# Performance work log

Measured on AMD Instinct MI355X. Metric: run time of the kernel, lower is better.

The kernel has to match this reference:

```python
"""One inference step of a 4-layer hybrid decoder trunk (interleaved sliding-window GQA with
attention sinks and a short gated convolution mixer, each followed by a PEER product-key
expert-retrieval channel mixer), run for a prompt group and a sample group with shared weights.

Inputs
  x_prompt     (BATCH, SEQ, D_MODEL)            new sequences, positions 0..SEQ-1
  x_sample     (DEC_BATCH, DEC_SEQ, D_MODEL)    new tokens at positions PAST_LEN..PAST_LEN+DEC_SEQ-1
  cache_k      (N_ATTN_LAYERS, DEC_BATCH, min(WINDOW, PAST_LEN), N_KV_HEADS, HEAD_DIM)  window key buffer
  cache_v      (N_ATTN_LAYERS, DEC_BATCH, min(WINDOW, PAST_LEN), N_KV_HEADS, HEAD_DIM)  window value buffer
  state_conv   (N_CONV_LAYERS, DEC_BATCH, CONV_W - 1, D_CONV)  last gated conv-input rows
  then the weights.

Output tuple
  y_prompt            (BATCH, SEQ, D_MODEL)
  y_sample            (DEC_BATCH, DEC_SEQ, D_MODEL)
  new_k_prompt        (N_ATTN_LAYERS, BATCH, min(WINDOW, SEQ), N_KV_HEADS, HEAD_DIM)
  new_v_prompt        (N_ATTN_LAYERS, BATCH, min(WINDOW, SEQ), N_KV_HEADS, HEAD_DIM)
  new_conv_prompt     (N_CONV_LAYERS, BATCH, CONV_W - 1, D_CONV)
  new_k_sample        (N_ATTN_LAYERS, DEC_BATCH, min(WINDOW, PAST_LEN), N_KV_HEADS, HEAD_DIM)
  new_v_sample        (N_ATTN_LAYERS, DEC_BATCH, min(WINDOW, PAST_LEN), N_KV_HEADS, HEAD_DIM)
  new_conv_sample     (N_CONV_LAYERS, DEC_BATCH, CONV_W - 1, D_CONV)
Window buffers hold the last min(WINDOW, len) key/value rows; conv buffers the last CONV_W-1 conv-input rows.
"""
import math
import jax, jax.numpy as jnp
from jax import lax

D_MODEL = 1024
BATCH = 4
SEQ = 4096
DEPTH = 4
DEC_BATCH = 128
DEC_SEQ = 4
PAST_LEN = 8192

N_MIXERS = 2
N_ATTN_LAYERS = (DEPTH + 1) // 2
N_CONV_LAYERS = DEPTH // 2
HEAD_DIM = 64
N_HEADS = D_MODEL // HEAD_DIM
N_KV_HEADS = 4
GROUP = N_HEADS // N_KV_HEADS
QKV_DIM = (N_HEADS + 2 * N_KV_HEADS) * HEAD_DIM
WINDOW = 128
BLOCK = 128
ATTN_SCALE = HEAD_DIM ** -0.5
NEG = -1e30
NUM_BUCKETS = 32
MAX_DISTANCE = 128
D_CONV = D_MODEL
CONV_W = 3
N_KEYS = 128
N_EXPERTS = N_KEYS * N_KEYS
PEER_HEADS = 8
D_KEY = 256
D_KEY_HALF = D_KEY // 2
PEER_TOPK = 16
PEER_CHUNK = 256
EPS = 1e-6


def rmsnorm(x, g):
    xf = x.astype(jnp.float32)
    y = xf * lax.rsqrt(jnp.mean(xf * xf, axis=-1, keepdims=True) + EPS)
    return (y * g.astype(jnp.float32)).astype(x.dtype)


def t5_bucket(dist):
    n = jnp.maximum(dist, 0)
    max_exact = NUM_BUCKETS // 2
    nf = jnp.maximum(n, 1).astype(jnp.float32)
    large = max_exact + (jnp.log(nf / max_exact) / math.log(MAX_DISTANCE / max_exact)
                         * (NUM_BUCKETS - max_exact)).astype(jnp.int32)
    large = jnp.minimum(large, NUM_BUCKETS - 1)
    return jnp.where(n < max_exact, n, large)


def rel_pos_bias(dist, rel_bias):
    return jnp.transpose(jnp.take(rel_bias, t5_bucket(dist), axis=0), (2, 0, 1))


def qkv_split(xn, w_qkv):
    B, T, _ = xn.shape
    qkv = xn @ w_qkv
    hq = N_HEADS * HEAD_DIM
    hk = N_KV_HEADS * HEAD_DIM
    q = qkv[..., :hq].reshape(B, T, N_HEADS, HEAD_DIM)
    k = qkv[..., hq:hq + hk].reshape(B, T, N_KV_HEADS, HEAD_DIM)
    v = qkv[..., hq + hk:].reshape(B, T, N_KV_HEADS, HEAD_DIM)
    return q, k, v


def window_attention(q, k, v, bias, mask, sinks):
    B, N, Q, _, _ = q.shape
    C = k.shape[2]
    qg = q.reshape(B, N, Q, N_KV_HEADS, GROUP, HEAD_DIM)
    s = jnp.einsum('bnqhgd,bnchd->bnhgqc', qg, k, preferred_element_type=jnp.float32) * ATTN_SCALE
    s = s + bias.reshape(N_KV_HEADS, GROUP, Q, C).astype(jnp.float32)
    s = jnp.where(mask[None, :, None, None], s, NEG)
    sink = sinks.reshape(N_KV_HEADS, GROUP).astype(jnp.float32)[:, :, None, None]
    m = jnp.maximum(jnp.max(s, axis=-1, keepdims=True), sink)
    p = jnp.exp(s - m)
    p = p / (jnp.sum(p, axis=-1, keepdims=True) + jnp.exp(sink - m))
    o = jnp.einsum('bnhgqc,bnchd->bnqhgd', p, v.astype(jnp.float32))
    return o.reshape(B, N, Q, N_HEADS * HEAD_DIM).astype(q.dtype)


def swa_prompt(xn, w_qkv, sinks, w_o, rel_bias):
    B, S, _ = xn.shape
    nb = S // BLOCK
    q, k, v = qkv_split(xn, w_qkv)
    pad = jnp.zeros((B, BLOCK, N_KV_HEADS, HEAD_DIM), k.dtype)
    def band(t):
        prev = jnp.concatenate([pad, t], axis=1)[:, :S].reshape(B, nb, BLOCK, N_KV_HEADS, HEAD_DIM)
        return jnp.concatenate([prev, t.reshape(B, nb, BLOCK, N_KV_HEADS, HEAD_DIM)], axis=2)
    kb, vb = band(k), band(v)
    r = jnp.arange(BLOCK, dtype=jnp.int32)
    c = jnp.arange(2 * BLOCK, dtype=jnp.int32)
    dist = r[:, None] - c[None, :] + BLOCK
    kpos = (jnp.arange(nb, dtype=jnp.int32)[:, None] - 1) * BLOCK + c[None, :]
    mask = ((dist >= 0) & (dist < WINDOW))[None] & (kpos >= 0)[:, None, :]
    o = window_attention(q.reshape(B, nb, BLOCK, N_HEADS, HEAD_DIM), kb, vb,
                         rel_pos_bias(dist, rel_bias), mask, sinks)
    out = o.reshape(B, S, N_HEADS * HEAD_DIM) @ w_o
    rows = min(WINDOW, S)
    return out, k[:, S - rows:], v[:, S - rows:]


def swa_sample(xn, cache_k, cache_v, w_qkv, sinks, w_o, rel_bias):
    B, T, _ = xn.shape
    W = cache_k.shape[1]
    q, k, v = qkv_split(xn, w_qkv)
    kc = jnp.concatenate([cache_k.astype(k.dtype), k], axis=1)
    vc = jnp.concatenate([cache_v.astype(v.dtype), v], axis=1)
    j = jnp.arange(T, dtype=jnp.int32)
    c = jnp.arange(W + T, dtype=jnp.int32)
    dist = j[:, None] + W - c[None, :]
    mask = ((dist >= 0) & (dist < WINDOW))[None]
    o = window_attention(q[:, None], kc[:, None], vc[:, None], rel_pos_bias(dist, rel_bias), mask, sinks)
    out = o.reshape(B, T, N_HEADS * HEAD_DIM) @ w_o
    return out, kc[:, -W:], vc[:, -W:]


def short_conv(xn, buf, w_in, w_conv, w_out):
    T = xn.shape[1]
    bch = xn @ w_in
    b_gate = bch[..., :D_CONV]
    c_gate = bch[..., D_CONV:2 * D_CONV]
    h = bch[..., 2 * D_CONV:]
    u = c_gate * h
    up = jnp.concatenate([buf.astype(u.dtype), u], axis=1)
    y = sum(w_conv[i] * up[:, i:i + T] for i in range(CONV_W))
    return (b_gate * y) @ w_out, up[:, -(CONV_W - 1):]


def peer(xn, w_q, sub_keys, u_tab, v_tab):
    shp = xn.shape
    x2 = xn.reshape(-1, D_MODEL)
    T = x2.shape[0]
    n_chunks = -(-T // PEER_CHUNK)
    xp = jnp.pad(x2, ((0, n_chunks * PEER_CHUNK - T), (0, 0))).reshape(n_chunks, PEER_CHUNK, D_MODEL)

    def one(xc):
        q = (xc @ w_q).reshape(PEER_CHUNK, PEER_HEADS, 2, D_KEY_HALF)
        s = jnp.einsum('thpd,hpkd->thpk', q, sub_keys)
        sv, si = lax.top_k(s, PEER_TOPK)
        cand = (sv[:, :, 0, :, None] + sv[:, :, 1, None, :]).reshape(PEER_CHUNK, PEER_HEADS, -1)
        cidx = (si[:, :, 0, :, None] * N_KEYS + si[:, :, 1, None, :]).reshape(PEER_CHUNK, PEER_HEADS, -1)
        best, pos = lax.top_k(cand, PEER_TOPK)
        idx = jnp.take_along_axis(cidx, pos, axis=-1)
        g = jax.nn.softmax(best.astype(jnp.float32), axis=-1).astype(xc.dtype)
        u = jnp.take(u_tab, idx, axis=0)
        act = jax.nn.gelu(jnp.einsum('td,thkd->thk', xc, u), approximate=False)
        v = jnp.take(v_tab, idx, axis=0)
        return jnp.einsum('thk,thkd->td', g * act, v)

    y = lax.map(one, xp).reshape(-1, D_MODEL)[:T]
    return y.reshape(shp)


def setup_inputs(seed: int = 0) -> dict:
    key = jax.random.key(seed)
    ks = jax.random.split(key, 20)
    n = jax.random.normal
    f32 = jnp.float32
    win_rows = min(WINDOW, PAST_LEN)
    return {
        "x_prompt": n(ks[0], (BATCH, SEQ, D_MODEL), f32),
        "x_sample": n(ks[1], (DEC_BATCH, DEC_SEQ, D_MODEL), f32),
        "cache_k": n(ks[2], (N_ATTN_LAYERS, DEC_BATCH, win_rows, N_KV_HEADS, HEAD_DIM), f32),
        "cache_v": n(ks[3], (N_ATTN_LAYERS, DEC_BATCH, win_rows, N_KV_HEADS, HEAD_DIM), f32),
        "state_conv": n(ks[4], (N_CONV_LAYERS, DEC_BATCH, CONV_W - 1, D_CONV), f32),
        "norm_mix_g": 1.0 + 0.02 * n(ks[5], (DEPTH, D_MODEL), f32),
        "norm_ffn_g": 1.0 + 0.02 * n(ks[6], (DEPTH, D_MODEL), f32),
        "norm_final_g": 1.0 + 0.02 * n(ks[7], (D_MODEL,), f32),
        "rel_bias": 0.5 * n(ks[8], (NUM_BUCKETS, N_HEADS), f32),
        "attn_w_qkv": n(ks[9], (N_ATTN_LAYERS, D_MODEL, QKV_DIM), f32) * D_MODEL ** -0.5,
        "attn_sinks": n(ks[10], (N_ATTN_LAYERS, N_HEADS), f32),
        "attn_w_o": n(ks[11], (N_ATTN_LAYERS, N_HEADS * HEAD_DIM, D_MODEL), f32) * (N_HEADS * HEAD_DIM) ** -0.5,
        "conv_w_in": n(ks[12], (N_CONV_LAYERS, D_MODEL, 3 * D_CONV), f32) * D_MODEL ** -0.5,
        "conv_w": n(ks[13], (N_CONV_LAYERS, CONV_W, D_CONV), f32) * CONV_W ** -0.5,
        "conv_w_out": n(ks[14], (N_CONV_LAYERS, D_CONV, D_MODEL), f32) * D_CONV ** -0.5,
        "peer_w_q": n(ks[15], (DEPTH, D_MODEL, PEER_HEADS * D_KEY), f32) * D_MODEL ** -0.5,
        "peer_sub_keys": n(ks[16], (DEPTH, PEER_HEADS, 2, N_KEYS, D_KEY_HALF), f32) * D_KEY_HALF ** -0.5,
        "peer_u": n(ks[17], (DEPTH, N_EXPERTS, D_MODEL), f32) * D_MODEL ** -0.5,
        "peer_v": n(ks[18], (DEPTH, N_EXPERTS, D_MODEL), f32) * (PEER_HEADS * PEER_TOPK) ** -0.5,
    }


def reference(x_prompt, x_sample, cache_k, cache_v, state_conv, norm_mix_g, norm_ffn_g, norm_final_g,
              rel_bias, attn_w_qkv, attn_sinks, attn_w_o, conv_w_in, conv_w, conv_w_out,
              peer_w_q, peer_sub_keys, peer_u, peer_v):
    hp, hs = x_prompt, x_sample
    kp_l, vp_l, cp_l, ks_l, vs_l, cs_l = [], [], [], [], [], []
    for i in range(DEPTH):
        j = i // N_MIXERS
        g = norm_mix_g[i]
        if i % N_MIXERS == 0:
            mp, kp, vp = swa_prompt(rmsnorm(hp, g), attn_w_qkv[j], attn_sinks[j], attn_w_o[j], rel_bias)
            ms, kn, vn = swa_sample(rmsnorm(hs, g), cache_k[j], cache_v[j], attn_w_qkv[j],
                                    attn_sinks[j], attn_w_o[j], rel_bias)
            kp_l.append(kp); vp_l.append(vp); ks_l.append(kn); vs_l.append(vn)
        else:
            zero_buf = jnp.zeros((hp.shape[0], CONV_W - 1, D_CONV), hp.dtype)
            mp, cp = short_conv(rmsnorm(hp, g), zero_buf, conv_w_in[j], conv_w[j], conv_w_out[j])
            ms, cn = short_conv(rmsnorm(hs, g), state_conv[j], conv_w_in[j], conv_w[j], conv_w_out[j])
            cp_l.append(cp); cs_l.append(cn)
        hp = hp + mp
        hs = hs + ms
        gf = norm_ffn_g[i]
        hp = hp + peer(rmsnorm(hp, gf), peer_w_q[i], peer_sub_keys[i], peer_u[i], peer_v[i])
        hs = hs + peer(rmsnorm(hs, gf), peer_w_q[i], peer_sub_keys[i], peer_u[i], peer_v[i])
    y_prompt = rmsnorm(hp, norm_final_g)
    y_sample = rmsnorm(hs, norm_final_g)
    return (y_prompt, y_sample,
            jnp.stack(kp_l), jnp.stack(vp_l), jnp.stack(cp_l),
            jnp.stack(ks_l), jnp.stack(vs_l), jnp.stack(cs_l))
```

## Files before the change

kernel.hip:

```cpp
#include <hip/hip_runtime.h>
#include <hip/hip_cooperative_groups.h>
#include <cstdio>
namespace cg = cooperative_groups;

typedef unsigned short bf16_t;
typedef short bf16x8 __attribute__((ext_vector_type(8)));
typedef float f32x4 __attribute__((ext_vector_type(4)));
typedef float f32x2 __attribute__((ext_vector_type(2)));
typedef unsigned u32x4 __attribute__((ext_vector_type(4)));
typedef unsigned u32x2 __attribute__((ext_vector_type(2)));
typedef int i32x8 __attribute__((ext_vector_type(8)));
typedef int i32x2 __attribute__((ext_vector_type(2)));

#ifndef XPROBE
#define XPROBE 0
#endif
#ifndef DUPMASK
#define DUPMASK 0
#endif
#ifndef ONE_LAUNCH
#define ONE_LAUNCH 1
#define PEER_KEY_SCALE 1048576.0f
#define CVT_QKV_UNITS 512
#endif

constexpr int TP = 16384, TS = 512, T = TP + TS;
constexpr int NTHREADS = 512;
constexpr int LDS_BYTES = 163840;
constexpr int NPHASES = 30;
constexpr float EPS = 1e-6f;
constexpr long O_YP = 0, O_YS = 16777216, O_KP = 17301504, O_VP = 17563648, O_CP = 17825792, O_KS = 17842176, O_VS = 26230784, O_CS = 34619392;

constexpr size_t al256(size_t x) { return (x + 255) & ~(size_t)255; }
constexpr size_t WS_H = 0;
constexpr size_t WS_HB = WS_H + al256((size_t)T * 1024 * 4);
constexpr size_t WS_SSQ = WS_HB + al256((size_t)T * 1024 * 2);
constexpr size_t WS_Q = WS_SSQ + al256((size_t)T * 16 * 4);
constexpr size_t WS_K = WS_Q + al256((size_t)T * 1024 * 2);
constexpr size_t WS_V = WS_K + al256((size_t)T * 256 * 2);
constexpr size_t WS_O = WS_V + al256((size_t)T * 256 * 2);
constexpr size_t WS_BG = WS_O + al256((size_t)T * 1024 * 2);
constexpr size_t WS_UB = WS_BG + al256((size_t)T * 1024 * 2);
constexpr size_t WS_SELI = WS_UB + al256((size_t)T * 1024 * 2);
constexpr size_t WS_SELG = WS_SELI + al256((size_t)T * 128 * 4);
constexpr size_t WS_SELSU = WS_SELG + al256((size_t)T * 128 * 4);
constexpr size_t WS_WQKV = WS_SELSU + al256((size_t)T * 128 * 4);
constexpr size_t WS_WO = WS_WQKV + al256((size_t)2 * 1536 * 1024 * 2);
constexpr size_t WS_WIN = WS_WO + al256((size_t)2 * 1024 * 1024 * 2);
constexpr size_t WS_WOUT = WS_WIN + al256((size_t)2 * 3072 * 1024 * 2);
constexpr size_t WS_WQ = WS_WOUT + al256((size_t)2 * 1024 * 1024 * 2);
constexpr size_t WS_SUBK = WS_WQ + al256((size_t)4 * 2048 * 1024 * 2);
constexpr size_t WS_PART = WS_SUBK + al256((size_t)4 * 8 * 2 * 128 * 128 * 2);
constexpr size_t WS_BAR = WS_PART + al256((size_t)T * 8 * 128 * 4);
constexpr size_t WS_DMY = WS_BAR + al256(16384);
constexpr size_t WS_U8 = WS_DMY + al256((size_t)T * 1024 * 4 + (size_t)T * 1024 * 2 + (size_t)T * 16 * 4 + (size_t)T * 128 * 4 + 4096);
constexpr size_t WS_V8 = WS_U8 + al256((size_t)4 * 16384 * 1024);
constexpr size_t WS_SU = WS_V8 + al256((size_t)4 * 16384 * 1024);
constexpr size_t WS_SV = WS_SU + al256((size_t)4 * 16384 * 4);
constexpr size_t WS_END = WS_SV + al256((size_t)4 * 16384 * 4);

struct Params {
    const float *x_prompt, *x_sample, *cache_k, *cache_v, *state_conv, *g_mix, *g_ffn, *g_final, *rel_bias, *w_qkv, *sinks, *w_o, *w_in, *conv_w, *w_out, *w_q, *sub_keys, *peer_u, *peer_v;
    float* out;
    unsigned char* ws;
    int phase_lo, phase_hi;
    __device__ __forceinline__ float* h() const { return (float*)(ws + WS_H); }
    __device__ __forceinline__ bf16_t* hb() const { return (bf16_t*)(ws + WS_HB); }
    __device__ __forceinline__ float* ssq() const { return (float*)(ws + WS_SSQ); }
    __device__ __forceinline__ bf16_t* q() const { return (bf16_t*)(ws + WS_Q); }
    __device__ __forceinline__ bf16_t* k() const { return (bf16_t*)(ws + WS_K); }
    __device__ __forceinline__ bf16_t* v() const { return (bf16_t*)(ws + WS_V); }
    __device__ __forceinline__ bf16_t* o() const { return (bf16_t*)(ws + WS_O); }
    __device__ __forceinline__ bf16_t* bg() const { return (bf16_t*)(ws + WS_BG); }
    __device__ __forceinline__ bf16_t* ub() const { return (bf16_t*)(ws + WS_UB); }
    __device__ __forceinline__ int* sel_idx() const { return (int*)(ws + WS_SELI); }
    __device__ __forceinline__ float* sel_g() const { return (float*)(ws + WS_SELG); }
    __device__ __forceinline__ float* sel_su() const { return (float*)(ws + WS_SELSU); }
    __device__ __forceinline__ bf16_t* wqkv_t() const { return (bf16_t*)(ws + WS_WQKV); }
    __device__ __forceinline__ bf16_t* wo_t() const { return (bf16_t*)(ws + WS_WO); }
    __device__ __forceinline__ bf16_t* win_t() const { return (bf16_t*)(ws + WS_WIN); }
    __device__ __forceinline__ bf16_t* wout_t() const { return (bf16_t*)(ws + WS_WOUT); }
    __device__ __forceinline__ bf16_t* wq_t() const { return (bf16_t*)(ws + WS_WQ); }
    __device__ __forceinline__ bf16_t* subk() const { return (bf16_t*)(ws + WS_SUBK); }
    __device__ __forceinline__ float* part() const { return (float*)(ws + WS_PART); }
    __device__ __forceinline__ unsigned* bar() const { return (unsigned*)(ws + WS_BAR); }
    __device__ __forceinline__ float* dmy() const { return (float*)(ws + WS_DMY); }
    __device__ __forceinline__ unsigned char* u8() const { return ws + WS_U8; }
    __device__ __forceinline__ unsigned char* v8() const { return ws + WS_V8; }
    __device__ __forceinline__ float* su() const { return (float*)(ws + WS_SU); }
    __device__ __forceinline__ float* sv() const { return (float*)(ws + WS_SV); }
};

__device__ const unsigned char kBucket[128] = {0,1,2,3,4,5,6,7,8,9,10,11,12,13,14,15,16,16,16,17,17,18,18,18,19,19,19,20,20,20,20,21,21,21,21,22,22,22,22,22,23,23,23,23,23,23,24,24,24,24,24,24,25,25,25,25,25,25,25,26,26,26,26,26,26,26,26,27,27,27,27,27,27,27,27,27,27,28,28,28,28,28,28,28,28,28,28,29,29,29,29,29,29,29,29,29,29,29,29,30,30,30,30,30,30,30,30,30,30,30,30,30,30,31,31,31,31,31,31,31,31,31,31,31,31,31,31,31};

__device__ __forceinline__ unsigned pk_bf16(float lo, float hi) { unsigned r; asm("v_cvt_pk_bf16_f32 %0, %1, %2" : "=v"(r) : "v"(lo), "v"(hi)); return r; }
__device__ __forceinline__ bf16_t f2bf(float x) { return (bf16_t)(pk_bf16(x, 0.f) & 0xffffu); }
__device__ __forceinline__ float bf2f(unsigned b) { return __uint_as_float(b << 16); }
__device__ __forceinline__ float bflo(unsigned w) { return __uint_as_float(w << 16); }
__device__ __forceinline__ float bfhi(unsigned w) { return __uint_as_float(w & 0xffff0000u); }
__device__ __forceinline__ void wg_barrier() { asm volatile("" ::: "memory"); __builtin_amdgcn_s_barrier(); asm volatile("" ::: "memory"); }
__device__ __forceinline__ void lds_barrier() { asm volatile("s_waitcnt lgkmcnt(0)" ::: "memory"); __builtin_amdgcn_s_barrier(); asm volatile("" ::: "memory"); }
__device__ __forceinline__ void full_barrier() { asm volatile("s_waitcnt vmcnt(0) lgkmcnt(0)" ::: "memory"); __builtin_amdgcn_s_barrier(); asm volatile("" ::: "memory"); }

__device__ __forceinline__ int lane_id() { int l; asm volatile("v_mbcnt_lo_u32_b32 %0, -1, 0\n\tv_mbcnt_hi_u32_b32 %0, -1, %0" : "=v"(l)); return l; }
__device__ __forceinline__ int opaque_tid(int wv) { int t = (wv << 6) | lane_id(); asm volatile("" : "+v"(t)); return t; }
template <int CTRL> __device__ __forceinline__ float dpp_f(float v) { return __int_as_float(__builtin_amdgcn_update_dpp(0, __float_as_int(v), CTRL, 0xf, 0xf, true)); }
__device__ __forceinline__ float row16_sum(float v) {
    v += dpp_f<0xB1>(v);
    v += dpp_f<0x4E>(v);
    v += dpp_f<0x141>(v);
    v += dpp_f<0x140>(v);
    return v;
}
__device__ __forceinline__ float wave_sum(float v) {
    v = row16_sum(v);
    v += __shfl_xor(v, 16); v += __shfl_xor(v, 32);
    return v;
}

__device__ __forceinline__ int lds_byte(int r, int c) { int st = (r >> 4) * 2 + (c >> 5), rr = r & 15, cc = c & 31, ob = rr * 64 + cc * 2; return st * 1024 + (ob ^ (((ob >> 9) & 1) << 5)); }
__device__ __forceinline__ void stage_rc(int b, int& R, int& C) { int st = b / 1024, sb = b % 1024, swz = sb ^ (((sb >> 9) & 1) << 5); R = (st >> 1) * 16 + swz / 64; C = (st & 1) * 32 + (swz % 64) / 2; }

__device__ __forceinline__ int perm32(int rho) { const int n = rho >> 4, i = rho & 15; return 8 * (i >> 2) + 4 * n + (i & 3); }
__device__ __forceinline__ void stage_half(const bf16_t* G, long row0, int ld, int col0, unsigned char* dst, int tid) {
#pragma unroll
    for (int i = 0; i < 2; ++i) {
        int b = tid * 16 + i * 8192; int R, C; stage_rc(b, R, C);
        __builtin_amdgcn_global_load_lds((const unsigned*)(G + (row0 + R) * ld + col0 + C), (unsigned*)(dst + b), 16, 0, 0);
    }
}

__device__ __forceinline__ void stage_offsets(int tid, int ld, unsigned (&voff)[2]) {
#pragma unroll
    for (int i = 0; i < 2; ++i) { int b = tid * 16 + i * 8192; int R, C; stage_rc(b, R, C); voff[i] = (unsigned)(R * ld + C) * 2u; }
}
__device__ __forceinline__ void stage_half_u(const bf16_t* ubase, const unsigned (&voff)[2], unsigned char* dst, int tid) {
#pragma unroll
    for (int i = 0; i < 2; ++i)
        __builtin_amdgcn_global_load_lds((const unsigned*)((const unsigned char*)ubase + voff[i]), (unsigned*)(dst + tid * 16 + i * 8192), 16, 0, 0);
}

__device__ __forceinline__ f32x4 mfma16(bf16x8 a, bf16x8 b, f32x4 c) { return __builtin_amdgcn_mfma_f32_16x16x32_bf16(a, b, c, 0, 0, 0); }

__device__ __forceinline__ float row_rstd(const float* ssq, long row) {
    const f32x4* p = (const f32x4*)(ssq + (unsigned)(row * 16));
    f32x4 a = p[0], b = p[1], c = p[2], d = p[3];
    float s = ((a[0] + a[1]) + (a[2] + a[3])) + ((b[0] + b[1]) + (b[2] + b[3])) + ((c[0] + c[1]) + (c[2] + c[3])) + ((d[0] + d[1]) + (d[2] + d[3]));
    return rsqrtf(s * (1.0f / 1024.0f) + EPS);
}
__device__ __forceinline__ f32x4 row_ssq_q(const float* ssq, long row, int fq) { return *(const f32x4*)(ssq + (unsigned)(row * 16 + 4 * fq)); }
__device__ __forceinline__ float row_rstd_q(const f32x4 a) {
    float s = (a[0] + a[1]) + (a[2] + a[3]);
    { const auto sw = __builtin_amdgcn_permlane16_swap(__float_as_uint(s), __float_as_uint(s), false, false); const unsigned s0 = sw[0], s1 = sw[1]; s = __uint_as_float(s0) + __uint_as_float(s1); }
    { const auto sw = __builtin_amdgcn_permlane32_swap(__float_as_uint(s), __float_as_uint(s), false, false); const unsigned s0 = sw[0], s1 = sw[1]; s = __uint_as_float(s0) + __uint_as_float(s1); }
    return rsqrtf(s * (1.0f / 1024.0f) + EPS);
}

template <int NBH> struct GemmCfg;
template <> struct GemmCfg<1> { static constexpr int MR = 2, NR = 4; };
template <> struct GemmCfg<2> { static constexpr int MR = 4, NR = 4; };

template <int NBH>
__device__ __forceinline__ void gemm_kloop(const int tid, const bf16_t* A, long arow0, const bf16_t* Bt, long brow0, unsigned char* lds, f32x4 (&acc)[GemmCfg<NBH>::MR][GemmCfg<NBH>::NR]) {
    constexpr int MR = GemmCfg<NBH>::MR, NR = GemmCfg<NBH>::NR;
    constexpr int SS = (1 + NBH) * 16384, NS = NBH == 1 ? 4 : 3, NL = 2 * (1 + NBH);
    const int wid = tid >> 6, lane = tid & 63, fr = lane & 15, fq = lane >> 4;
    int arow, bhalf, brow;
    if (NBH == 1) { arow = 32 * (wid >> 1); bhalf = 0; brow = 64 * (wid & 1); }
    else { arow = 64 * (wid >> 2); bhalf = (wid & 3) >> 1; brow = 64 * (wid & 1); }
#pragma unroll
    for (int m = 0; m < MR; ++m)
#pragma unroll
        for (int n = 0; n < NR; ++n) acc[m][n] = (f32x4){0.f, 0.f, 0.f, 0.f};
    unsigned voff[2]; stage_offsets(tid, 1024, voff);
    auto issue = [&](int kt) {
        unsigned char* base = lds + (kt % NS) * SS;
        stage_half_u(A + (arow0 * 1024 + kt * 64), voff, base, tid);
#pragma unroll
        for (int hb = 0; hb < NBH; ++hb) stage_half_u(Bt + ((brow0 + 128 * hb) * 1024 + kt * 64), voff, base + 16384 * (1 + hb), tid);
    };
#pragma unroll
    for (int kt = 0; kt < NS - 1; ++kt) issue(kt);
#pragma unroll
    for (int t = 0; t < 16; ++t) {
        constexpr int dummy = 0; (void)dummy;
        const int younger = (15 - t) < (NS - 2) ? (15 - t) : (NS - 2);
        if (younger * NL == 12) asm volatile("s_waitcnt vmcnt(12)" ::: "memory");
        else if (younger * NL == 8) asm volatile("s_waitcnt vmcnt(8)" ::: "memory");
        else if (younger * NL == 6) asm volatile("s_waitcnt vmcnt(6)" ::: "memory");
        else if (younger * NL == 4) asm volatile("s_waitcnt vmcnt(4)" ::: "memory");
        else asm volatile("s_waitcnt vmcnt(0)" ::: "memory");
        wg_barrier();
        if (t + NS - 1 < 16) issue(t + NS - 1);
        const unsigned char* Ab = lds + (t % NS) * SS;
        const unsigned char* Bb = Ab + 16384 * (1 + bhalf);
#pragma unroll
        for (int k = 0; k < 2; ++k) {
            bf16x8 a[MR], b[NR];
#pragma unroll
            for (int m = 0; m < MR; ++m) a[m] = *(const bf16x8*)(Ab + lds_byte(arow + 16 * m + fr, 32 * k + 8 * fq));
#pragma unroll
            for (int n = 0; n < NR; ++n) b[n] = *(const bf16x8*)(Bb + lds_byte(brow + 16 * n + fr, 32 * k + 8 * fq));
#pragma unroll
            for (int m = 0; m < MR; ++m)
#pragma unroll
                for (int n = 0; n < NR; ++n) acc[m][n] = mfma16(b[n], a[m], acc[m][n]);
        }
    }
    lds_barrier();
}

struct TileDesc { const float* W; int ldw, k0, n0; bf16_t* out; const float* gs; float hasg; int mode; };
__device__ __forceinline__ TileDesc tile_desc(const Params& p, int u) {
    TileDesc d; int v = u;
    if (v < 768) { int l = v / 384, r = v % 384; d = TileDesc{p.w_qkv + (long)l * 1024 * 1536, 1536, (r / 24) * 64, (r % 24) * 64, p.wqkv_t() + (long)l * 1536 * 1024, p.g_mix + (2 * l) * 1024, 1.f, 0}; return d; }
    v -= 768;
    if (v < 512) { int l = v / 256, r = v % 256; d = TileDesc{p.w_o + (long)l * 1024 * 1024, 1024, (r / 16) * 64, (r % 16) * 64, p.wo_t() + (long)l * 1024 * 1024, p.g_mix, 0.f, 0}; return d; }
    v -= 512;
    if (v < 1536) { int l = v / 768, r = v % 768; d = TileDesc{p.w_in + (long)l * 1024 * 3072, 3072, (r / 48) * 64, (r % 48) * 64, p.win_t() + (long)l * 3072 * 1024, p.g_mix + (2 * l + 1) * 1024, 1.f, 1}; return d; }
    v -= 1536;
    if (v < 512) { int l = v / 256, r = v % 256; d = TileDesc{p.w_out + (long)l * 1024 * 1024, 1024, (r / 16) * 64, (r % 16) * 64, p.wout_t() + (long)l * 1024 * 1024, p.g_mix, 0.f, 0}; return d; }
    v -= 512;
    { int l = v / 512, r = v % 512; d = TileDesc{p.w_q + (long)l * 1024 * 2048, 2048, (r / 32) * 64, (r % 32) * 64, p.wq_t() + (long)l * 2048 * 1024, p.g_ffn + l * 1024, 1.f, 0}; return d; }
}
__device__ __forceinline__ void tile_load(const int tid, const TileDesc& d, f32x4 (&x)[2]) {
#pragma unroll
    for (int i = 0; i < 2; ++i) { const int idx = tid + 512 * i, k = idx >> 4, n4 = idx & 15; x[i] = __builtin_nontemporal_load((const f32x4*)(d.W + (long)(d.k0 + k) * d.ldw + d.n0 + n4 * 4)); }
}
__device__ __forceinline__ void tile_finish(const int tid, const TileDesc& d, const f32x4 (&x)[2], float* tile) {
#pragma unroll
    for (int i = 0; i < 2; ++i) { const int idx = tid + 512 * i, k = idx >> 4, n4 = idx & 15; *(f32x4*)(tile + k * 68 + n4 * 4) = x[i]; }
    __syncthreads();
    const int nl = tid & 63, kq = tid >> 6;
    const f32x4 g0 = *(const f32x4*)(d.gs + d.k0 + 8 * kq), g1 = *(const f32x4*)(d.gs + d.k0 + 8 * kq + 4);
    float v[8];
#pragma unroll
    for (int i = 0; i < 8; ++i) { const float g = (i < 4 ? g0[i] : g1[i - 4]) * d.hasg + (1.0f - d.hasg); v[i] = tile[(8 * kq + i) * 68 + nl] * g; }
    const int n = d.n0 + nl; int orow = n;
    if (d.mode == 1 && n >= 1024) { const int ch = (n - 1024) & 1023; const int isH = (n >= 2048); orow = 1024 + 8 * (ch >> 2) + 4 * isH + (ch & 3); }
    u32x4 w; w.x = pk_bf16(v[0], v[1]); w.y = pk_bf16(v[2], v[3]); w.z = pk_bf16(v[4], v[5]); w.w = pk_bf16(v[6], v[7]);
    *(u32x4*)(d.out + (long)orow * 1024 + d.k0 + 8 * kq) = w;
    __syncthreads();
}

__device__ __forceinline__ void convert_tables(const Params& p, const int wid, const int lane, const int layer, const int first, const int stride, const int lo, const int hi) {
    for (int u = lo + first; u < hi; u += stride) {
        f32x4 x[4][4];
#pragma unroll
        for (int q = 0; q < 4; ++q) {
            const int r = (u * 8 + wid) * 4 + q; const int tbl = r >> 14; const long rr = (long)layer * 16384 + (r & 16383);
            const float* src = (tbl ? p.peer_v : p.peer_u) + rr * 1024;
#pragma unroll
            for (int i = 0; i < 4; ++i) x[q][i] = __builtin_nontemporal_load((const f32x4*)(src + 256 * i + 4 * lane));
        }
#pragma unroll
        for (int q = 0; q < 4; ++q) {
            const int r = (u * 8 + wid) * 4 + q; const int tbl = r >> 14; const long rr = (long)layer * 16384 + (r & 16383);
            float am = 0.f;
#pragma unroll
            for (int i = 0; i < 4; ++i) am = fmaxf(am, fmaxf(fmaxf(fabsf(x[q][i][0]), fabsf(x[q][i][1])), fmaxf(fabsf(x[q][i][2]), fabsf(x[q][i][3]))));
#pragma unroll
            for (int o = 32; o >= 1; o >>= 1) am = fmaxf(am, __shfl_xor(am, o));
            const float inv = am > 0.f ? 416.0f / am : 0.f; const float sc = am > 0.f ? am / 416.0f : 1.0f;
            u32x4 w;
#pragma unroll
            for (int i = 0; i < 4; ++i) { int t0 = __builtin_amdgcn_cvt_pk_fp8_f32(x[q][i][0] * inv, x[q][i][1] * inv, 0, false); t0 = __builtin_amdgcn_cvt_pk_fp8_f32(x[q][i][2] * inv, x[q][i][3] * inv, t0, true); w[i] = (unsigned)t0; }
            *(u32x4*)((tbl ? p.v8() : p.u8()) + (((rr >> 14) * 8 + (lane >> 3)) * 16384 + (rr & 16383)) * 128 + 16 * (lane & 7)) = w;
            if (lane == 0) (tbl ? p.sv() : p.su())[rr] = sc;
        }
    }
}

__device__ __forceinline__ void prep_phase(const int wv, const Params& p, unsigned char* lds) {
    asm volatile("; ==== PHASE prep");
    const int tid = opaque_tid(wv), wid = tid >> 6, lane = tid & 63;
    const int G = gridDim.x; int B = blockIdx.x; asm volatile("" : "+s"(B));
    float* tile = (float*)lds;
    if (B < 5376) {
        TileDesc dc = tile_desc(p, B); f32x4 xc[2]; tile_load(tid, dc, xc);
        for (int u = B; u < 5376; u += G) {
            const int un = u + G < 5376 ? u + G : u;
            const TileDesc dn = tile_desc(p, un); f32x4 xn[2]; tile_load(tid, dn, xn);
            tile_finish(tid, dc, xc, tile);
            dc = dn; xc[0] = xn[0]; xc[1] = xn[1];
        }
    }
    for (int u = B; u < 256; u += G) {
        long e = (long)u * 4096 + tid * 8;
        f32x4 a = __builtin_nontemporal_load((const f32x4*)(p.sub_keys + e)), b = __builtin_nontemporal_load((const f32x4*)(p.sub_keys + e + 4));
        a = a * PEER_KEY_SCALE; b = b * PEER_KEY_SCALE;
        u32x4 w; w.x = pk_bf16(a[0], a[1]); w.y = pk_bf16(a[2], a[3]); w.z = pk_bf16(b[0], b[1]); w.w = pk_bf16(b[2], b[3]);
        *(u32x4*)(p.subk() + e) = w;
    }
    convert_tables(p, wid, lane, 0, B, G, ((G & 7) == 0 && (48 % (G >> 3)) != 0) ? CVT_QKV_UNITS : 0, 1024);
    for (int u = B; u < T / 32; u += G) {
        f32x4 x[4][4];
#pragma unroll
        for (int q = 0; q < 4; ++q) {
            const long t = (long)(u * 8 + wid) * 4 + q;
            const float* src = t < TP ? p.x_prompt + t * 1024 : p.x_sample + (t - TP) * 1024;
#pragma unroll
            for (int i = 0; i < 4; ++i) x[q][i] = __builtin_nontemporal_load((const f32x4*)(src + 256 * i + 4 * lane));
        }
#pragma unroll
        for (int q = 0; q < 4; ++q) {
            const long t = (long)(u * 8 + wid) * 4 + q;
            float ss = 0.f;
#pragma unroll
            for (int i = 0; i < 4; ++i) {
                const f32x4 xv = x[q][i];
                u32x2 w; w.x = pk_bf16(xv[0], xv[1]); w.y = pk_bf16(xv[2], xv[3]);
                *(u32x2*)(p.hb() + t * 1024 + 256 * i + 4 * lane) = w;
                ss += (xv[0] * xv[0] + xv[1] * xv[1]) + (xv[2] * xv[2] + xv[3] * xv[3]);
            }
            ss = wave_sum(ss);
            if (lane < 16) p.ssq()[t * 16 + lane] = lane == 0 ? ss : 0.f;
        }
    }
}

#define LAS __attribute__((address_space(3)))
template <class Epi>
__device__ __forceinline__ void gemm256_units(const int tid, LAS unsigned char* lds, const bf16_t* A, const bf16_t* Bt, const int nN, const int u0, const int G, const int nunits, const Epi& E) {
    constexpr int K = 1024, BK = 64, HALF = 128, HTB = HALF * BK * 2, nt = K / BK;
    const int wid = __builtin_amdgcn_readfirstlane(tid >> 6), lane = tid & 63, wr = wid >> 2, wc = wid & 3, fr = lane & 15, fq = lane >> 4;
    int u = u0;
    if (u >= nunits) return;
    unsigned voff[2], voffB[2];
#pragma unroll
    for (int i = 0; i < 2; ++i) { int R, C; stage_rc(tid * 16 + i * 8192, R, C); const int Rb = Epi::PERM ? ((R & ~31) + perm32(R & 31)) : R;
        voff[i] = (unsigned)(R * K + C) * 2u; voffB[i] = (unsigned)(Rb * K + C) * 2u; }
    const size_t kstep = (size_t)(BK * 2), hstep = (size_t)HALF * K * 2, tstep = 2 * hstep;
    const unsigned ldsw = (unsigned)wid * 1024u;
    const int aoff = lds_byte(wr * 64 + fr, fq * 8), boff = lds_byte(wc * 32 + fr, fq * 8);
#define PG8_SA(b, h) (((b) * 2 + (h)) * HTB)
#define PG8_SB(b, h) ((4 + (b) * 2 + (h)) * HTB)
#define PG8_STAGE_V(bufoff, gbase, vo) do { _Pragma("unroll") for (int _i = 0; _i < 2; ++_i) \
        __builtin_amdgcn_global_load_lds((const unsigned*)((const char*)(gbase) + (vo)[_i]), (LAS unsigned*)(lds + (bufoff) + ldsw + _i * 8192), 16, 0, 0); } while (0)
#define PG8_STAGE(bufoff, gbase) PG8_STAGE_V(bufoff, gbase, voff)
#define PG8_STAGEB(bufoff, gbase) PG8_STAGE_V(bufoff, gbase, voffB)
#define PG8_LDA(dst, b, h) do { _Pragma("unroll") for (int m = 0; m < 4; ++m) _Pragma("unroll") for (int k = 0; k < 2; ++k) dst[m][k] = *(const LAS bf16x8*)(lds + PG8_SA(b, h) + aoff + m * 2048 + k * 1024); } while (0)
#define PG8_LDB(dst, b, h) do { _Pragma("unroll") for (int n = 0; n < 2; ++n) _Pragma("unroll") for (int k = 0; k < 2; ++k) dst[n][k] = *(const LAS bf16x8*)(lds + PG8_SB(b, h) + boff + n * 2048 + k * 1024); } while (0)
#define PG8_MMA(ai, bj, At, Bt_) do { __builtin_amdgcn_s_setprio(1); _Pragma("unroll") for (int m = 0; m < 4; ++m) _Pragma("unroll") for (int n = 0; n < 2; ++n) _Pragma("unroll") for (int k = 0; k < 2; ++k) \
        acc[ai][bj][m][n] = __builtin_amdgcn_mfma_f32_16x16x32_bf16(Bt_[n][k], At[m][k], acc[ai][bj][m][n], 0, 0, 0); __builtin_amdgcn_s_setprio(0); } while (0)
#define PG8_WAIT_V(n) asm volatile("s_waitcnt vmcnt(" #n ")" ::: "memory")
#define PG8_WAIT_L(n) asm volatile("s_waitcnt lgkmcnt(" #n ")" ::: "memory")
#define PG8_BAR __builtin_amdgcn_s_barrier()
#define PG8_SCHED __builtin_amdgcn_sched_barrier(0)
    f32x4 acc[2][2][4][2];
#pragma unroll
    for (int a_ = 0; a_ < 2; ++a_)
#pragma unroll
        for (int b_ = 0; b_ < 2; ++b_)
#pragma unroll
            for (int m = 0; m < 4; ++m)
#pragma unroll
                for (int n = 0; n < 2; ++n) acc[a_][b_][m][n] = (f32x4){0.f, 0.f, 0.f, 0.f};
    bf16x8 At[4][2], B0[2][2], B1[2][2];
    int pm = u / nN, pn = u - pm * nN;
    const char* cA = (const char*)A + (size_t)pm * tstep; const char* cB = (const char*)Bt + (size_t)pn * tstep;
    PG8_STAGEB(PG8_SB(0, 0), cB); PG8_STAGE(PG8_SA(0, 0), cA); PG8_STAGEB(PG8_SB(0, 1), cB + hstep); PG8_STAGE(PG8_SA(0, 1), cA + hstep);
    if (wr == 1) PG8_BAR;
    PG8_WAIT_V(4); PG8_BAR;
    PG8_STAGEB(PG8_SB(1, 0), cB + kstep); PG8_STAGE(PG8_SA(1, 0), cA + kstep); PG8_STAGEB(PG8_SB(1, 1), cB + hstep + kstep);
    PG8_WAIT_V(6); PG8_BAR;
    for (;;) {
        const int un = u + G; const bool has_next = un < nunits;
        const int npm = has_next ? un / nN : pm, npn = has_next ? un - npm * nN : pn;
        const char* nA = (const char*)A + (size_t)npm * tstep; const char* nB = (const char*)Bt + (size_t)npn * tstep;
        for (int t = 0; t < nt; t += 2) {
            const bool last = (t == nt - 2);
            const char* a1 = cA + (size_t)(t + 1) * kstep;
            const char* a2 = last ? nA : cA + (size_t)(t + 2) * kstep; const char* b2 = last ? nB : cB + (size_t)(t + 2) * kstep;
            const char* a3 = a2 + kstep; const char* b3 = b2 + kstep;
            PG8_LDB(B0, 0, 0); PG8_SCHED; PG8_LDA(At, 0, 0); PG8_STAGE(PG8_SA(1, 1), a1 + hstep);
            PG8_WAIT_L(8); PG8_BAR; PG8_WAIT_L(0); PG8_MMA(0, 0, At, B0); PG8_BAR; PG8_SCHED;
            PG8_LDB(B1, 0, 1); PG8_STAGEB(PG8_SB(0, 0), b2);
            PG8_BAR; PG8_WAIT_L(0); PG8_MMA(0, 1, At, B1); PG8_BAR;
            PG8_LDA(At, 0, 1); PG8_STAGE(PG8_SA(0, 0), a2);
            PG8_BAR; PG8_WAIT_L(0); PG8_MMA(1, 0, At, B0); PG8_BAR; PG8_SCHED;
            PG8_STAGEB(PG8_SB(0, 1), b2 + hstep);
            PG8_WAIT_V(6); PG8_BAR; PG8_MMA(1, 1, At, B1); PG8_BAR;
            PG8_LDB(B0, 1, 0); PG8_SCHED; PG8_LDA(At, 1, 0); PG8_STAGE(PG8_SA(0, 1), a2 + hstep);
            PG8_WAIT_L(8); PG8_BAR; PG8_WAIT_L(0); PG8_MMA(0, 0, At, B0); PG8_BAR; PG8_SCHED;
            PG8_LDB(B1, 1, 1); PG8_STAGEB(PG8_SB(1, 0), b3);
            PG8_BAR; PG8_WAIT_L(0); PG8_MMA(0, 1, At, B1); PG8_BAR;
            PG8_LDA(At, 1, 1); PG8_STAGE(PG8_SA(1, 0), a3);
            PG8_BAR; PG8_WAIT_L(0); PG8_MMA(1, 0, At, B0); PG8_BAR; PG8_SCHED;
            PG8_STAGEB(PG8_SB(1, 1), b3 + hstep);
            PG8_WAIT_V(6); PG8_BAR; PG8_MMA(1, 1, At, B1); PG8_BAR;
        }
        if constexpr (!Epi::AFTER_DRAIN) E.tile(acc, pm, pn, wr, wc, fr, fq);
        if (!has_next) break;
#pragma unroll
        for (int a_ = 0; a_ < 2; ++a_)
#pragma unroll
            for (int b_ = 0; b_ < 2; ++b_)
#pragma unroll
                for (int m = 0; m < 4; ++m)
#pragma unroll
                    for (int n = 0; n < 2; ++n) acc[a_][b_][m][n] = (f32x4){0.f, 0.f, 0.f, 0.f};
        u = un; pm = npm; pn = npn; cA = nA; cB = nB;
    }
    PG8_WAIT_V(0);
    if (wr == 0) PG8_BAR;
    PG8_BAR;
    if constexpr (Epi::AFTER_DRAIN) E.tile(acc, pm, pn, wr, wc, fr, fq);
#undef PG8_SA
#undef PG8_SB
#undef PG8_STAGE
#undef PG8_STAGEB
#undef PG8_STAGE_V
#undef PG8_LDA
#undef PG8_LDB
#undef PG8_MMA
#undef PG8_WAIT_V
#undef PG8_WAIT_L
#undef PG8_BAR
#undef PG8_SCHED
}

template <class Epi> struct RowEpi {
    static constexpr bool AFTER_DRAIN = false, PERM = true;
    const Epi& E;
    __device__ __forceinline__ void tile(f32x4 (&acc)[2][2][4][2], int pm, int pn, int wr, int wc, int fr, int fq) const {
#pragma unroll
        for (int ai = 0; ai < 2; ++ai) {
            typename Epi::Ctx ctx[4];
#pragma unroll
            for (int m = 0; m < 4; ++m) {
                const long row = (long)pm * 256 + ai * 128 + wr * 64 + m * 16 + fr;
                E.row_fetch(ctx[m], row, fq);
#pragma unroll
                for (int bj = 0; bj < 2; ++bj) E.preload(ctx[m], bj, row, pn * 256 + bj * 128 + wc * 32 + 8 * fq);
            }
#pragma unroll
            for (int m = 0; m < 4; ++m) E.row_begin(ctx[m], (long)pm * 256 + ai * 128 + wr * 64 + m * 16 + fr, fq);
#pragma unroll
            for (int m = 0; m < 4; ++m) {
                const long row = (long)pm * 256 + ai * 128 + wr * 64 + m * 16 + fr;
#pragma unroll
                for (int bj = 0; bj < 2; ++bj) E.pair8(ctx[m], bj, row, pn * 256 + bj * 128 + wc * 32 + 8 * fq, acc[ai][bj][m][0], acc[ai][bj][m][1]);
                E.row_end(ctx[m], row, pn * 4 + wc, fq);
            }
        }
        asm volatile("s_waitcnt vmcnt(0)" ::: "memory");
    }
};
template <class Epi>
__device__ __forceinline__ void gemm_phase(const int wv, const bf16_t* A, const bf16_t* Bt, int nN, const Epi& E, unsigned char* lds, const int gx, const int gt) {
    asm volatile("; ==== PHASE gemm");
    const int tid = opaque_tid(wv);
    const bool xmap = (gridDim.x & 7) == 0;
    const int U8 = 8 * nN, G8 = (int)gridDim.x >> 3;
    const int bu0 = xmap ? gx * U8 + gt : (int)blockIdx.x, bus = xmap ? G8 : (int)gridDim.x, bub = xmap ? (gx + 1) * U8 : 64 * nN;
    for (int xr = 0; xr < ((XPROBE == 1 && Epi::IDEMPOTENT) ? 2 : 1); ++xr)
    gemm256_units(tid, (LAS unsigned char*)lds, A, Bt, nN, bu0, bus, bub, RowEpi<Epi>{E});
    const int wid = tid >> 6, lane = tid & 63, fr = lane & 15, fq = lane >> 4;
    const int nct = 4 * nN, nsmall = 8 * nct;
    unsigned voff, voffb; { int R, C; stage_rc(tid * 16, R, C); voff = (unsigned)(R * 1024 + C) * 2u; voffb = (unsigned)(((R & ~31) + perm32(R & 31)) * 1024 + C) * 2u; }
    const int remu = U8 % G8, nlight = (xmap && remu) ? (G8 - remu) * 8 : (int)gridDim.x;
    const int sidx = xmap ? (G8 - 1 - gt) * 8 + gx : (int)gridDim.x - 1 - (int)blockIdx.x;
    for (int xr = 0; xr < ((XPROBE == 2 && Epi::IDEMPOTENT) ? 2 : 1); ++xr)
    for (int us = sidx < nlight ? sidx : nsmall; us < nsmall; us += nlight) {
        const int rt = us / nct, ct = us - rt * nct;
        const unsigned char* ag = (const unsigned char*)(A + ((long)TP + 64 * rt) * 1024) + voff;
        const unsigned char* bg = (const unsigned char*)(Bt + (long)(64 * ct) * 1024) + voffb;
        auto issue = [&](int kt) {
            unsigned char* slot = lds + (kt & 7) * 16384;
            __builtin_amdgcn_global_load_lds((const unsigned*)(ag + kt * 128), (unsigned*)(slot + tid * 16), 16, 0, 0);
            __builtin_amdgcn_global_load_lds((const unsigned*)(bg + kt * 128), (unsigned*)(slot + 8192 + tid * 16), 16, 0, 0);
        };
        f32x4 acc[4];
#pragma unroll
        for (int n = 0; n < 4; ++n) acc[n] = (f32x4){0.f, 0.f, 0.f, 0.f};
#pragma unroll
        for (int kt = 0; kt < 7; ++kt) issue(kt);
#pragma unroll
        for (int t = 0; t < 16; ++t) {
            const int younger = (15 - t) < 6 ? (15 - t) : 6;
            if (younger == 6) asm volatile("s_waitcnt vmcnt(12)" ::: "memory");
            else if (younger == 5) asm volatile("s_waitcnt vmcnt(10)" ::: "memory");
            else if (younger == 4) asm volatile("s_waitcnt vmcnt(8)" ::: "memory");
            else if (younger == 3) asm volatile("s_waitcnt vmcnt(6)" ::: "memory");
            else if (younger == 2) asm volatile("s_waitcnt vmcnt(4)" ::: "memory");
            else if (younger == 1) asm volatile("s_waitcnt vmcnt(2)" ::: "memory");
            else asm volatile("s_waitcnt vmcnt(0)" ::: "memory");
            wg_barrier();
            if (t + 7 < 16) issue(t + 7);
            if (wid < 4) {
                const unsigned char* Ab = lds + (t & 7) * 16384; const unsigned char* Bb = Ab + 8192;
#pragma unroll
                for (int k = 0; k < 2; ++k) {
                    const bf16x8 a = *(const bf16x8*)(Ab + lds_byte(16 * wid + fr, 32 * k + 8 * fq));
#pragma unroll
                    for (int n = 0; n < 4; ++n) acc[n] = mfma16(*(const bf16x8*)(Bb + lds_byte(16 * n + fr, 32 * k + 8 * fq)), a, acc[n]);
                }
            }
        }
        lds_barrier();
        if (wid < 4) {
            const long row = (long)TP + 64 * rt + 16 * wid + fr; const int col0 = 64 * ct + 8 * fq;
            typename Epi::Ctx ctx; E.row_fetch(ctx, row, fq);
            E.preload(ctx, 0, row, col0); E.preload(ctx, 1, row, col0 + 32);
            E.row_begin(ctx, row, fq);
            E.pair8(ctx, 0, row, col0, acc[0], acc[1]);
            E.pair8(ctx, 1, row, col0 + 32, acc[2], acc[3]);
            E.row_end(ctx, row, ct, fq);
        }
    }
    if constexpr (Epi::CONVERT) {
        if (xmap && remu != 0 && sidx < nlight) convert_tables(E.p, wid, lane, 2 * E.j, sidx, nlight, 0, CVT_QKV_UNITS);
    }
}

struct EpiQKV {
    static constexpr bool IDEMPOTENT = true, CONVERT = true;
    const Params& p; int j;
    struct Ctx { float rs; int ko, vo; f32x4 part; };
    __device__ __forceinline__ void row_fetch(Ctx& c, long row, int fq) const { c.part = row_ssq_q(p.ssq(), row, fq); }
    __device__ __forceinline__ void preload(Ctx&, int, long, int) const {}
    __device__ __forceinline__ void row_begin(Ctx& c, long row, int fq) const {
        c.rs = row_rstd_q(c.part);
        int ko = -1, vo = -1;
        if (row < TP) { const int s = (int)(row & 4095); if (s >= 3968) { const int r = ((j * 4 + (int)(row >> 12)) * 128 + (s - 3968)) * 256; ko = (int)O_KP + r; vo = (int)O_VP + r; } }
        else { const int ts = (int)(row - TP); const int r = ((j * 128 + (ts >> 2)) * 128 + 124 + (ts & 3)) * 256; ko = (int)O_KS + r; vo = (int)O_VS + r; }
        c.ko = ko; c.vo = vo;
    }
    __device__ __forceinline__ void pair8(const Ctx& c, int, long row, int col, f32x4 a0, f32x4 a1) const {
        const f32x4 v0 = a0 * c.rs, v1 = a1 * c.rs;
        u32x4 w; w.x = pk_bf16(v0[0], v0[1]); w.y = pk_bf16(v0[2], v0[3]); w.z = pk_bf16(v1[0], v1[1]); w.w = pk_bf16(v1[2], v1[3]);
        if (col < 1024) *(u32x4*)(p.q() + row * 1024 + col) = w;
        else if (col < 1280) { *(u32x4*)(p.k() + row * 256 + (col - 1024)) = w; if (c.ko >= 0) { float* o = p.out + (unsigned)(c.ko + (col - 1024)); __builtin_nontemporal_store(v0, (f32x4*)o); __builtin_nontemporal_store(v1, (f32x4*)(o + 4)); } }
        else { *(u32x4*)(p.v() + row * 256 + (col - 1280)) = w; if (c.vo >= 0) { float* o = p.out + (unsigned)(c.vo + (col - 1280)); __builtin_nontemporal_store(v0, (f32x4*)o); __builtin_nontemporal_store(v1, (f32x4*)(o + 4)); } }
    }
    __device__ __forceinline__ void row_end(Ctx&, long, int, int) const {}
};

struct EpiRes {
    static constexpr bool IDEMPOTENT = false, CONVERT = false;
    const bf16_t* hin; bf16_t* hbout; float* ssqout;
    struct Ctx { float ss; u32x4 hw[2]; };
    __device__ __forceinline__ void row_fetch(Ctx&, long, int) const {}
    __device__ __forceinline__ void row_begin(Ctx& c, long, int) const { c.ss = 0.f; }
    __device__ __forceinline__ void preload(Ctx& c, int k, long row, int col) const { c.hw[k] = *(const u32x4*)(hin + row * 1024 + col); }
    __device__ __forceinline__ void pair8(Ctx& c, int k, long row, int col, f32x4 a0, f32x4 a1) const {
        const u32x4 hw = c.hw[k];
        const f32x4 v0 = (f32x4){bflo(hw.x), bfhi(hw.x), bflo(hw.y), bfhi(hw.y)} + a0, v1 = (f32x4){bflo(hw.z), bfhi(hw.z), bflo(hw.w), bfhi(hw.w)} + a1;
        u32x4 w; w.x = pk_bf16(v0[0], v0[1]); w.y = pk_bf16(v0[2], v0[3]); w.z = pk_bf16(v1[0], v1[1]); w.w = pk_bf16(v1[2], v1[3]);
        *(u32x4*)(hbout + row * 1024 + col) = w;
        c.ss += ((v0[0] * v0[0] + v0[1] * v0[1]) + (v0[2] * v0[2] + v0[3] * v0[3])) + ((v1[0] * v1[0] + v1[1] * v1[1]) + (v1[2] * v1[2] + v1[3] * v1[3]));
    }
    __device__ __forceinline__ void row_end(Ctx& c, long row, int part, int fq) const {
        float ss = c.ss; ss += __shfl_xor(ss, 16); ss += __shfl_xor(ss, 32);
        if (fq == 0) ssqout[row * 16 + part] = ss;
    }
};

struct EpiWin {
    static constexpr bool IDEMPOTENT = true, CONVERT = false;
    const Params& p; int j;
    struct Ctx { float rs; int co; f32x4 part; };
    __device__ __forceinline__ void row_fetch(Ctx& c, long row, int fq) const { c.part = row_ssq_q(p.ssq(), row, fq); }
    __device__ __forceinline__ void preload(Ctx&, int, long, int) const {}
    __device__ __forceinline__ void row_begin(Ctx& c, long row, int fq) const {
        c.rs = row_rstd_q(c.part); int co = -1;
        if (row < TP) { const int s = (int)(row & 4095); if (s >= 4094) co = (int)O_CP + ((j * 4 + (int)(row >> 12)) * 2 + (s - 4094)) * 1024; }
        else { const int ts = (int)(row - TP); if ((ts & 3) >= 2) co = (int)O_CS + ((j * 128 + (ts >> 2)) * 2 + ((ts & 3) - 2)) * 1024; }
        c.co = co;
    }
    __device__ __forceinline__ void pair8(Ctx& c, int, long row, int col, f32x4 a0, f32x4 a1) const {
        if (col < 1024) {
            const f32x4 v0 = a0 * c.rs, v1 = a1 * c.rs;
            u32x4 w; w.x = pk_bf16(v0[0], v0[1]); w.y = pk_bf16(v0[2], v0[3]); w.z = pk_bf16(v1[0], v1[1]); w.w = pk_bf16(v1[2], v1[3]);
            *(u32x4*)(p.bg() + row * 1024 + col) = w;
        } else {
            const int ch = (col - 1024) >> 1;
            const f32x4 u = (a0 * c.rs) * (a1 * c.rs);
            u32x2 w; w.x = pk_bf16(u[0], u[1]); w.y = pk_bf16(u[2], u[3]);
            *(u32x2*)(p.ub() + row * 1024 + ch) = w;
            if (c.co >= 0) __builtin_nontemporal_store(u, (f32x4*)(p.out + (unsigned)(c.co + ch)));
        }
    }
    __device__ __forceinline__ void row_end(Ctx&, long, int, int) const {}
};

__device__ __forceinline__ void attn_core(const unsigned char* Ks, const unsigned char* Vt, int vstride, int kb0, bf16x8 q0, bf16x8 q1,
                                          const float* btab_h, int dbase, int cmin, int cmax, float sink, int fr, int fq, f32x4 (&o)[4]) {
    f32x4 s[10];
#pragma unroll
    for (int kb = 0; kb < 10; ++kb) {
        const unsigned char* kr = Ks + (16 * (kb0 + kb) + fr) * 144 + 16 * fq;
        bf16x8 a0 = *(const bf16x8*)kr, a1 = *(const bf16x8*)(kr + 64);
        f32x4 z = (f32x4){0.f, 0.f, 0.f, 0.f};
        z = mfma16(a0, q0, z); z = mfma16(a1, q1, z);
        s[kb] = z;
        if (kb == 4) __builtin_amdgcn_sched_barrier(0);
    }
    float m = sink;
#pragma unroll
    for (int kb = 0; kb < 10; ++kb)
#pragma unroll
        for (int jj = 0; jj < 4; ++jj) {
            const int c = 16 * (kb0 + kb) + 4 * fq + jj; const int dist = dbase - c;
            const bool valid = dist >= 0 && dist < 128 && c >= cmin && c < cmax;
            const float bias = btab_h[dist & 127];
            const float sv = valid ? s[kb][jj] * 0.125f + bias : -1e30f;
            s[kb][jj] = sv; m = fmaxf(m, sv);
        }
    m = fmaxf(m, __shfl_xor(m, 16)); m = fmaxf(m, __shfl_xor(m, 32));
    float l = 0.f;
#pragma unroll
    for (int kb = 0; kb < 10; ++kb)
#pragma unroll
        for (int jj = 0; jj < 4; ++jj) { const float sv = s[kb][jj]; const float pe = sv > -1e29f ? __expf(sv - m) : 0.f; s[kb][jj] = pe; l += pe; }
    l += __shfl_xor(l, 16); l += __shfl_xor(l, 32);
    l += __expf(sink - m);
    const float inv = 1.0f / l;
    bf16x8 pb[5];
#pragma unroll
    for (int kk = 0; kk < 5; ++kk) {
        u32x4 w; w.x = pk_bf16(s[2 * kk][0], s[2 * kk][1]); w.y = pk_bf16(s[2 * kk][2], s[2 * kk][3]); w.z = pk_bf16(s[2 * kk + 1][0], s[2 * kk + 1][1]); w.w = pk_bf16(s[2 * kk + 1][2], s[2 * kk + 1][3]);
        pb[kk] = __builtin_bit_cast(bf16x8, w);
    }
#pragma unroll
    for (int db = 0; db < 4; ++db) {
        f32x4 z = (f32x4){0.f, 0.f, 0.f, 0.f};
#pragma unroll
        for (int kk = 0; kk < 5; ++kk) {
            const unsigned char* vr = Vt + (16 * db + fr) * vstride + (16 * (kb0 + 2 * kk) + 4 * fq) * 2;
            u32x2 lo = *(const u32x2*)vr, hi = *(const u32x2*)(vr + 32);
            u32x4 w; w.x = lo.x; w.y = lo.y; w.z = hi.x; w.w = hi.y;
            z = mfma16(__builtin_bit_cast(bf16x8, w), pb[kk], z);
        }
        o[db] = z * inv;
    }
}
__device__ __forceinline__ void attn_core_l2(const unsigned char* Ks, const unsigned char* Vt, int vstride, int kb0, bf16x8 q0, bf16x8 q1,
                                          const float* btab_h, int dbase, int cmin, int cmax, float sink, int fr, int fq, f32x4 (&o)[4]) {
    f32x4 s[10];
#pragma unroll
    for (int kb = 0; kb < 10; ++kb) {
        const unsigned char* kr = Ks + (16 * (kb0 + kb) + fr) * 144 + 16 * fq;
        bf16x8 a0 = *(const bf16x8*)kr, a1 = *(const bf16x8*)(kr + 64);
        f32x4 z = (f32x4){0.f, 0.f, 0.f, 0.f};
        z = mfma16(a0, q0, z); z = mfma16(a1, q1, z);
        s[kb] = z;
        if (kb == 4) __builtin_amdgcn_sched_barrier(0);
    }
    float m = sink;
#pragma unroll
    for (int kb = 0; kb < 10; ++kb)
#pragma unroll
        for (int jj = 0; jj < 4; ++jj) {
            const int c = 16 * (kb0 + kb) + 4 * fq + jj; const int dist = dbase - c;
            const bool valid = dist >= 0 && dist < 128 && c >= cmin && c < cmax;
            const float bias = btab_h[dist & 127];
            const float sv = valid ? s[kb][jj] * 0.18033688f + bias : -1e30f;
            s[kb][jj] = sv; m = fmaxf(m, sv);
        }
    m = fmaxf(m, __shfl_xor(m, 16)); m = fmaxf(m, __shfl_xor(m, 32));
    float l = 0.f;
#pragma unroll
    for (int kb = 0; kb < 10; ++kb)
#pragma unroll
        for (int jj = 0; jj < 4; ++jj) { const float pe = __builtin_amdgcn_exp2f(s[kb][jj] - m); s[kb][jj] = pe; l += pe; }
    l += __shfl_xor(l, 16); l += __shfl_xor(l, 32);
    l += __builtin_amdgcn_exp2f(sink - m);
    const float inv = 1.0f / l;
    bf16x8 pb[5];
#pragma unroll
    for (int kk = 0; kk < 5; ++kk) {
        u32x4 w; w.x = pk_bf16(s[2 * kk][0], s[2 * kk][1]); w.y = pk_bf16(s[2 * kk][2], s[2 * kk][3]); w.z = pk_bf16(s[2 * kk + 1][0], s[2 * kk + 1][1]); w.w = pk_bf16(s[2 * kk + 1][2], s[2 * kk + 1][3]);
        pb[kk] = __builtin_bit_cast(bf16x8, w);
    }
#pragma unroll
    for (int db = 0; db < 4; ++db) {
        f32x4 z = (f32x4){0.f, 0.f, 0.f, 0.f};
#pragma unroll
        for (int kk = 0; kk < 5; ++kk) {
            const unsigned char* vr = Vt + (16 * db + fr) * vstride + (16 * (kb0 + 2 * kk) + 4 * fq) * 2;
            u32x2 lo = *(const u32x2*)vr, hi = *(const u32x2*)(vr + 32);
            u32x4 w; w.x = lo.x; w.y = lo.y; w.z = hi.x; w.w = hi.y;
            z = mfma16(__builtin_bit_cast(bf16x8, w), pb[kk], z);
        }
        o[db] = z * inv;
    }
}
__device__ __forceinline__ void attn_core_9(const unsigned char* Ks, const unsigned char* Vt, int vstride, int kb0, bf16x8 q0, bf16x8 q1,
                                          const float* btab_h, int dbase, int cmin, int cmax, float sink, int fr, int fq, f32x4 (&o)[4]) {
    f32x4 s[9];
#pragma unroll
    for (int kb = 0; kb < 9; ++kb) {
        const unsigned char* kr = Ks + (16 * (kb0 + kb) + fr) * 144 + 16 * fq;
        bf16x8 a0 = *(const bf16x8*)kr, a1 = *(const bf16x8*)(kr + 64);
        f32x4 z = (f32x4){0.f, 0.f, 0.f, 0.f};
        z = mfma16(a0, q0, z); z = mfma16(a1, q1, z);
        s[kb] = z;
        if (kb == 4) __builtin_amdgcn_sched_barrier(0);
    }
    float m = sink;
#pragma unroll
    for (int kb = 0; kb < 9; ++kb)
#pragma unroll
        for (int jj = 0; jj < 4; ++jj) {
            const int c = 16 * (kb0 + kb) + 4 * fq + jj; const int dist = dbase - c;
            const bool valid = dist >= 0 && dist < 128 && c >= cmin && c < cmax;
            const float bias = btab_h[dist & 127];
            const float sv = valid ? s[kb][jj] * 0.18033688f + bias : -1e30f;
            s[kb][jj] = sv; m = fmaxf(m, sv);
        }
    m = fmaxf(m, __shfl_xor(m, 16)); m = fmaxf(m, __shfl_xor(m, 32));
    float l = 0.f;
#pragma unroll
    for (int kb = 0; kb < 9; ++kb)
#pragma unroll
        for (int jj = 0; jj < 4; ++jj) { const float pe = __builtin_amdgcn_exp2f(s[kb][jj] - m); s[kb][jj] = pe; l += pe; }
    l += __shfl_xor(l, 16); l += __shfl_xor(l, 32);
    l += __builtin_amdgcn_exp2f(sink - m);
    const float inv = 1.0f / l;
    bf16x8 pb[4];
#pragma unroll
    for (int kk = 0; kk < 4; ++kk) {
        u32x4 w; w.x = pk_bf16(s[2 * kk][0], s[2 * kk][1]); w.y = pk_bf16(s[2 * kk][2], s[2 * kk][3]); w.z = pk_bf16(s[2 * kk + 1][0], s[2 * kk + 1][1]); w.w = pk_bf16(s[2 * kk + 1][2], s[2 * kk + 1][3]);
        pb[kk] = __builtin_bit_cast(bf16x8, w);
    }
    u32x4 w8; w8.x = pk_bf16(s[8][0], s[8][1]); w8.y = pk_bf16(s[8][2], s[8][3]); w8.z = 0u; w8.w = 0u;
    const bf16x8 pb8 = __builtin_bit_cast(bf16x8, w8);
#pragma unroll
    for (int db = 0; db < 4; ++db) {
        f32x4 z = (f32x4){0.f, 0.f, 0.f, 0.f};
#pragma unroll
        for (int kk = 0; kk < 4; ++kk) {
            const unsigned char* vr = Vt + (16 * db + fr) * vstride + (16 * (kb0 + 2 * kk) + 4 * fq) * 2;
            u32x2 lo = *(const u32x2*)vr, hi = *(const u32x2*)(vr + 32);
            u32x4 w; w.x = lo.x; w.y = lo.y; w.z = hi.x; w.w = hi.y;
            z = mfma16(__builtin_bit_cast(bf16x8, w), pb[kk], z);
        }
        { const u32x2 lo = *(const u32x2*)(Vt + (16 * db + fr) * vstride + (16 * (kb0 + 8) + 4 * fq) * 2); u32x4 w; w.x = lo.x; w.y = lo.y; w.z = lo.x; w.w = lo.y; z = mfma16(__builtin_bit_cast(bf16x8, w), pb8, z); }
        o[db] = z * inv;
    }
}
__device__ __forceinline__ void attn_core_h(const unsigned char* Ks, const unsigned char* Vt, int vstride, int kb0, bf16x8 q0, bf16x8 q1,
                                          const float (&be)[9][4], int cmin, float sink, int fr, int fq, f32x4 (&o)[4]) {
    f32x4 s[9];
#pragma unroll
    for (int kb = 0; kb < 9; ++kb) {
        const unsigned char* kr = Ks + (16 * (kb0 + kb) + fr) * 144 + 16 * fq;
        bf16x8 a0 = *(const bf16x8*)kr, a1 = *(const bf16x8*)(kr + 64);
        f32x4 z = (f32x4){0.f, 0.f, 0.f, 0.f};
        z = mfma16(a0, q0, z); z = mfma16(a1, q1, z);
        s[kb] = z;
        if (kb == 4) __builtin_amdgcn_sched_barrier(0);
    }
    float m = sink;
#pragma unroll
    for (int kb = 0; kb < 9; ++kb)
#pragma unroll
        for (int jj = 0; jj < 4; ++jj) {
            const int c = 16 * (kb0 + kb) + 4 * fq + jj;
            const float sv0 = __builtin_fmaf(s[kb][jj], 0.18033688f, be[kb][jj]);
            const float sv = c >= cmin ? sv0 : -1e30f;
            s[kb][jj] = sv; m = fmaxf(m, sv);
        }
    m = fmaxf(m, __shfl_xor(m, 16)); m = fmaxf(m, __shfl_xor(m, 32));
    float l = 0.f;
#pragma unroll
    for (int kb = 0; kb < 9; ++kb)
#pragma unroll
        for (int jj = 0; jj < 4; ++jj) { const float pe = __builtin_amdgcn_exp2f(s[kb][jj] - m); s[kb][jj] = pe; l += pe; }
    l += __shfl_xor(l, 16); l += __shfl_xor(l, 32);
    l += __builtin_amdgcn_exp2f(sink - m);
    const float inv = 1.0f / l;
    bf16x8 pb[4];
#pragma unroll
    for (int kk = 0; kk < 4; ++kk) {
        u32x4 w; w.x = pk_bf16(s[2 * kk][0], s[2 * kk][1]); w.y = pk_bf16(s[2 * kk][2], s[2 * kk][3]); w.z = pk_bf16(s[2 * kk + 1][0], s[2 * kk + 1][1]); w.w = pk_bf16(s[2 * kk + 1][2], s[2 * kk + 1][3]);
        pb[kk] = __builtin_bit_cast(bf16x8, w);
    }
    u32x4 w8; w8.x = pk_bf16(s[8][0], s[8][1]); w8.y = pk_bf16(s[8][2], s[8][3]); w8.z = 0u; w8.w = 0u;
    const bf16x8 pb8 = __builtin_bit_cast(bf16x8, w8);
#pragma unroll
    for (int db = 0; db < 4; ++db) {
        f32x4 z = (f32x4){0.f, 0.f, 0.f, 0.f};
#pragma unroll
        for (int kk = 0; kk < 4; ++kk) {
            const unsigned char* vr = Vt + (16 * db + fr) * vstride + (16 * (kb0 + 2 * kk) + 4 * fq) * 2;
            u32x2 lo = *(const u32x2*)vr, hi = *(const u32x2*)(vr + 32);
            u32x4 w; w.x = lo.x; w.y = lo.y; w.z = hi.x; w.w = hi.y;
            z = mfma16(__builtin_bit_cast(bf16x8, w), pb[kk], z);
        }
        { const u32x2 lo = *(const u32x2*)(Vt + (16 * db + fr) * vstride + (16 * (kb0 + 8) + 4 * fq) * 2); u32x4 w; w.x = lo.x; w.y = lo.y; w.z = lo.x; w.w = lo.y; z = mfma16(__builtin_bit_cast(bf16x8, w), pb8, z); }
        o[db] = z * inv;
    }
}

__device__ __forceinline__ void attn_phase(const int wv, const Params& p, int j, unsigned char* lds) {
    asm volatile("; ==== PHASE attn");
    const int tid = opaque_tid(wv), wid = tid >> 6, lane = tid & 63, fr = lane & 15, fq = lane >> 4;
    int bid = blockIdx.x; asm volatile("" : "+s"(bid));
    u32x4 kreg[4], vreg[4];
    auto kv_load = [&](int u) {
        const int b = u >> 7, n = (u >> 2) & 31, kvh = u & 3;
        {   const int row = tid >> 1, half = tid & 1;
            const long tok = (long)b * 4096 + (long)(n - 1) * 128 + row;
            const bool ok = !(n == 0 && row < 128);
            const u32x4* src = (const u32x4*)(p.k() + (ok ? tok : 0) * 256 + kvh * 64 + half * 32);
#pragma unroll
            for (int i = 0; i < 4; ++i) { const u32x4 w = src[i]; kreg[i] = ok ? w : w ^ w; } }
        {   const int key = tid & 255, dp = tid >> 8;
            const long tok = (long)b * 4096 + (long)(n - 1) * 128 + key;
            const bool ok = !(n == 0 && key < 128);
            const u32x4* src = (const u32x4*)(p.v() + (ok ? tok : 0) * 256 + kvh * 64 + dp * 32);
#pragma unroll
            for (int i = 0; i < 4; ++i) { const u32x4 w = src[i]; vreg[i] = ok ? w : w ^ w; } }
    };
    if (bid < 512) kv_load(bid);
    int u = bid;
    for (; u < 512; u += gridDim.x) {
        {
            const int b = u >> 7, n = (u >> 2) & 31, kvh = u & 3;
            unsigned char* Ks = lds; unsigned char* Vt = lds + 36864; float* btab = (float*)(lds + 70656);
            const int g = wid & 3, qh = wid >> 2, head = kvh * 4 + g;
            const bf16_t* qbase = p.q() + ((long)b * 4096 + n * 128 + 64 * qh + fr) * 1024 + head * 64 + 8 * fq;
            bf16x8 q0 = *(const bf16x8*)qbase, q1 = *(const bf16x8*)(qbase + 32);
            {   const int row = tid >> 1, half = tid & 1;
                u32x4* dst = (u32x4*)(Ks + row * 144 + half * 64);
#pragma unroll
                for (int i = 0; i < 4; ++i) dst[i] = kreg[i]; }
            {   const int key = tid & 255, dp = tid >> 8;
#pragma unroll
                for (int i = 0; i < 4; ++i) {
                    const u32x4 w = vreg[i];
                    bf16_t* dst = (bf16_t*)(Vt + (dp * 32 + 8 * i) * 528 + key * 2);
#pragma unroll
                    for (int e = 0; e < 4; ++e) { dst[(2 * e) * 264] = (bf16_t)(w[e] & 0xffffu); dst[(2 * e + 1) * 264] = (bf16_t)(w[e] >> 16); }
                } }
            { const int hl = tid >> 7, dist = tid & 127; btab[hl * 128 + dist] = p.rel_bias[kBucket[dist] * 16 + kvh * 4 + hl] * 1.44269504f; }
            lds_barrier();
            if (u + (int)gridDim.x < 512) kv_load(u + (int)gridDim.x);
            const float sink = p.sinks[j * 16 + head] * 1.44269504f;
            float be[9][4];
#pragma unroll
            for (int kb = 0; kb < 9; ++kb)
#pragma unroll
                for (int jj = 0; jj < 4; ++jj) { const int dist = 128 + fr - 16 * kb - 4 * fq - jj; const float bv = btab[g * 128 + (dist & 127)]; be[kb][jj] = (dist >= 0 && dist < 128) ? bv : -1e30f; }
#pragma unroll 1
            for (int qb = 0; qb < 4; ++qb) {
                const int r0 = 64 * qh + 16 * qb;
                const long tokq = (long)b * 4096 + n * 128 + r0 + fr;
                const int a = r0 >> 4; const int kb0 = a;
                const bf16_t* qn = qbase + (long)(qb < 3 ? 16 * (qb + 1) : 0) * 1024;
                const bf16x8 n0 = *(const bf16x8*)qn, n1 = *(const bf16x8*)(qn + 32);
                __builtin_amdgcn_sched_barrier(0);
                f32x4 o[4];
                attn_core_h(Ks, Vt, 528, kb0, q0, q1, be, n == 0 ? 128 : 0, sink, fr, fq, o);
#pragma unroll
                for (int db = 0; db < 4; ++db) { u32x2 w; w.x = pk_bf16(o[db][0], o[db][1]); w.y = pk_bf16(o[db][2], o[db][3]); *(u32x2*)(p.o() + tokq * 1024 + head * 64 + 16 * db + 4 * fq) = w; }
                q0 = n0; q1 = n1;
            }
            lds_barrier();
        }
    }
    for (; u < 768; u += gridDim.x) {
        {
            const int su = u - 512, b = su >> 1, kvp = su & 1;
            float* btab = (float*)(lds + 89088);
#pragma unroll
            for (int ib = 0; ib < 2; ++ib) {
                f32x4 kxs[4], vxs[4];
#pragma unroll
                for (int ii = 0; ii < 4; ++ii) {
                    const int e = tid + 512 * (4 * ib + ii); const int kl = e >> 11, c = (e >> 4) & 127, d = (e & 15) * 4;
                    const long off = ((long)(j * 128 + b) * 128 + c) * 256 + (2 * kvp + kl) * 64 + d;
                    kxs[ii] = __builtin_nontemporal_load((const f32x4*)(p.cache_k + off)); vxs[ii] = __builtin_nontemporal_load((const f32x4*)(p.cache_v + off));
                }
                __builtin_amdgcn_sched_barrier(0);
#pragma unroll
                for (int ii = 0; ii < 4; ++ii) {
                    const int e = tid + 512 * (4 * ib + ii); const int kl = e >> 11, c = (e >> 4) & 127, d = (e & 15) * 4;
                    const long off = ((long)(j * 128 + b) * 128 + c) * 256 + (2 * kvp + kl) * 64 + d;
                    const f32x4 kx = kxs[ii], vx = vxs[ii];
                    u32x2 w; w.x = pk_bf16(kx[0], kx[1]); w.y = pk_bf16(kx[2], kx[3]);
                    *(u32x2*)(lds + kl * 44544 + c * 144 + d * 2) = w;
                    bf16_t* vd = (bf16_t*)(lds + kl * 44544 + 23040 + d * 336 + c * 2);
                    vd[0] = f2bf(vx[0]); vd[168] = f2bf(vx[1]); vd[336] = f2bf(vx[2]); vd[504] = f2bf(vx[3]);
                }
            }
            {
                const int kl = tid >> 8, cc = (tid >> 6) & 3, d = tid & 63;
                const long tok = TP + b * 4 + cc;
                *(bf16_t*)(lds + kl * 44544 + (128 + cc) * 144 + d * 2) = p.k()[tok * 256 + (2 * kvp + kl) * 64 + d];
                *(bf16_t*)(lds + kl * 44544 + 23040 + d * 336 + (128 + cc) * 2) = p.v()[tok * 256 + (2 * kvp + kl) * 64 + d];
            }
            for (int e = tid; e < 2 * 28 * 64; e += NTHREADS) {
                const int kl = e / (28 * 64), r = e % (28 * 64), c = 132 + r / 64, d = r % 64;
                *(bf16_t*)(lds + kl * 44544 + c * 144 + d * 2) = 0;
                *(bf16_t*)(lds + kl * 44544 + 23040 + d * 336 + c * 2) = 0;
            }
            for (int e = tid; e < 1024; e += NTHREADS) { const int hl = e >> 7, dist = e & 127; btab[e] = p.rel_bias[kBucket[dist] * 16 + kvp * 8 + hl]; }
            lds_barrier();
            if (wid < 2) {
                const int kl = wid, kvh = 2 * kvp + kl, g = fr >> 2, jt = fr & 3, head = kvh * 4 + g;
                const long tok = TP + b * 4 + jt;
                const bf16_t* qp = p.q() + tok * 1024 + head * 64 + 8 * fq;
                bf16x8 q0 = *(const bf16x8*)qp, q1 = *(const bf16x8*)(qp + 32);
                const float sink = p.sinks[j * 16 + head];
                f32x4 o[4];
                attn_core(lds + kl * 44544, lds + kl * 44544 + 23040, 336, 0, q0, q1, btab + (kl * 4 + g) * 128, jt + 128, 0, 132, sink, fr, fq, o);
#pragma unroll
                for (int db = 0; db < 4; ++db) { u32x2 w; w.x = pk_bf16(o[db][0], o[db][1]); w.y = pk_bf16(o[db][2], o[db][3]); *(u32x2*)(p.o() + tok * 1024 + head * 64 + 16 * db + 4 * fq) = w; }
            }
            lds_barrier();
        }
    }
}

__device__ __forceinline__ void convz_phase(const int wv, const Params& p, int j) {
    asm volatile("; ==== PHASE convz");
    const float* cw = p.conv_w + j * 3 * 1024;
    const int tid = opaque_tid(wv);
    const int c8 = (tid & 127) * 8;
    float w0[8], w1[8], w2[8];
#pragma unroll
    for (int i = 0; i < 8; ++i) { w0[i] = cw[c8 + i]; w1[i] = cw[1024 + c8 + i]; w2[i] = cw[2048 + c8 + i]; }
    const long S = (long)gridDim.x * 4;
    for (long t0 = (long)blockIdx.x * 4 + (tid >> 7); t0 < TP; t0 += 4 * S) {
        u32x4 bw[4], u0[4], r1[4], r2[4];
#pragma unroll
        for (int q = 0; q < 4; ++q) {
            const long t = t0 + q * S, tc = t < TP ? t : TP - 1; const int s = (int)(tc & 4095);
            bw[q] = *(const u32x4*)(p.bg() + tc * 1024 + c8);
            u0[q] = *(const u32x4*)(p.ub() + tc * 1024 + c8);
            r1[q] = *(const u32x4*)(p.ub() + (tc - (s >= 1 ? 1 : 0)) * 1024 + c8);
            r2[q] = *(const u32x4*)(p.ub() + (tc - (s >= 2 ? 2 : 0)) * 1024 + c8);
        }
#pragma unroll
        for (int q = 0; q < 4; ++q) {
            const long t = t0 + q * S;
            if (t < TP) {
                const int s = (int)(t & 4095); const float m1 = s >= 1 ? 1.f : 0.f, m2 = s >= 2 ? 1.f : 0.f;
                float z[8];
#pragma unroll
                for (int i = 0; i < 8; ++i) {
                    const float uu = (i & 1) ? bfhi(u0[q][i >> 1]) : bflo(u0[q][i >> 1]);
                    const float bb = (i & 1) ? bfhi(bw[q][i >> 1]) : bflo(bw[q][i >> 1]);
                    const float a1 = ((i & 1) ? bfhi(r1[q][i >> 1]) : bflo(r1[q][i >> 1])) * m1;
                    const float a2 = ((i & 1) ? bfhi(r2[q][i >> 1]) : bflo(r2[q][i >> 1])) * m2;
                    z[i] = bb * (w0[i] * a2 + w1[i] * a1 + w2[i] * uu);
                }
                u32x4 w; w.x = pk_bf16(z[0], z[1]); w.y = pk_bf16(z[2], z[3]); w.z = pk_bf16(z[4], z[5]); w.w = pk_bf16(z[6], z[7]);
                *(u32x4*)(p.o() + t * 1024 + c8) = w;
            }
        }
    }
    for (long t = (long)TP + (long)blockIdx.x * 4 + (tid >> 7); t < T; t += (long)gridDim.x * 4) {
        u32x4 bw = *(const u32x4*)(p.bg() + t * 1024 + c8);
        u32x4 u0 = *(const u32x4*)(p.ub() + t * 1024 + c8);
        float u1[8], u2[8];
        bool h1, h2; const float *s1 = nullptr, *s2 = nullptr;
        if (t < TP) { const int s = (int)(t & 4095); h1 = s >= 1; h2 = s >= 2; }
        else { const long ts = t - TP; const int jt = (int)(ts & 3); const float* st = p.state_conv + ((long)(j * 128 + (ts >> 2)) * 2) * 1024 + c8;
               h1 = jt >= 1; h2 = jt >= 2; if (jt == 0) { s1 = st + 1024; s2 = st; } else if (jt == 1) { s2 = st + 1024; } }
        if (h1) { u32x4 w = *(const u32x4*)(p.ub() + (t - 1) * 1024 + c8);
#pragma unroll
            for (int i = 0; i < 4; ++i) { u1[2 * i] = bflo(w[i]); u1[2 * i + 1] = bfhi(w[i]); } }
        else if (s1) { f32x4 a = *(const f32x4*)s1, b = *(const f32x4*)(s1 + 4);
#pragma unroll
            for (int i = 0; i < 4; ++i) { u1[i] = a[i]; u1[4 + i] = b[i]; } }
        else {
#pragma unroll
            for (int i = 0; i < 8; ++i) u1[i] = 0.f; }
        if (h2) { u32x4 w = *(const u32x4*)(p.ub() + (t - 2) * 1024 + c8);
#pragma unroll
            for (int i = 0; i < 4; ++i) { u2[2 * i] = bflo(w[i]); u2[2 * i + 1] = bfhi(w[i]); } }
        else if (s2) { f32x4 a = *(const f32x4*)s2, b = *(const f32x4*)(s2 + 4);
#pragma unroll
            for (int i = 0; i < 4; ++i) { u2[i] = a[i]; u2[4 + i] = b[i]; } }
        else {
#pragma unroll
            for (int i = 0; i < 8; ++i) u2[i] = 0.f; }
        float z[8];
#pragma unroll
        for (int i = 0; i < 8; ++i) {
            const float uu = (i & 1) ? bfhi(u0[i >> 1]) : bflo(u0[i >> 1]);
            const float bb = (i & 1) ? bfhi(bw[i >> 1]) : bflo(bw[i >> 1]);
            z[i] = bb * (w0[i] * u2[i] + w1[i] * u1[i] + w2[i] * uu);
        }
        u32x4 w; w.x = pk_bf16(z[0], z[1]); w.y = pk_bf16(z[2], z[3]); w.z = pk_bf16(z[4], z[5]); w.w = pk_bf16(z[6], z[7]);
        *(u32x4*)(p.o() + t * 1024 + c8) = w;
    }
}

__device__ __forceinline__ int f2sort(float f) { int b = __float_as_int(f); return b ^ ((b >> 31) & 0x7fffffff); }
__device__ __forceinline__ float sort2f(int s) { return __int_as_float(s ^ ((s >> 31) & 0x7fffffff)); }
__device__ __forceinline__ int shx16(int v, bool oddrow) { const auto r = __builtin_amdgcn_permlane16_swap((unsigned)v, (unsigned)v, false, false); return oddrow ? (int)r[0] : (int)r[1]; }
__device__ __forceinline__ int shx32(int v, bool hi) { const auto r = __builtin_amdgcn_permlane32_swap((unsigned)v, (unsigned)v, false, false); return hi ? (int)r[0] : (int)r[1]; }
#define CE_DESC(a, b) { int _hi = max(a, b), _lo = min(a, b); a = _hi; b = _lo; }
__device__ __forceinline__ void bitonic_merge16(int (&a)[16]) {
#pragma unroll
    for (int jj = 8; jj >= 1; jj >>= 1)
#pragma unroll
        for (int i = 0; i < 16; ++i) { const int l = i ^ jj; if (l > i) CE_DESC(a[i], a[l]); }
}
__device__ __forceinline__ void bitonic_sort16(int (&a)[16]) {
#pragma unroll
    for (int k = 2; k <= 16; k <<= 1)
#pragma unroll
        for (int jj = k >> 1; jj >= 1; jj >>= 1)
#pragma unroll
            for (int i = 0; i < 16; ++i) {
                const int l = i ^ jj;
                if (l > i) { if ((i & k) == 0 || k == 16) { CE_DESC(a[i], a[l]); } else { CE_DESC(a[l], a[i]); } }
            }
}
constexpr unsigned char cOE16[126] = {0,1,2,3,0,2,1,3,1,2,4,5,6,7,4,6,5,7,5,6,0,4,2,6,2,4,1,5,3,7,3,5,1,2,3,4,5,6,8,9,10,11,8,10,9,11,9,10,12,13,14,15,12,14,13,15,13,14,8,12,10,14,10,12,9,13,11,15,11,13,9,10,11,12,13,14,0,8,4,12,4,8,2,10,6,14,6,10,2,4,6,8,10,12,1,9,5,13,5,9,3,11,7,15,7,11,3,5,7,9,11,13,1,2,3,4,5,6,7,8,9,10,11,12,13,14};
__device__ __forceinline__ void oe_sort16(int (&a)[16]) {
#pragma unroll
    for (int c = 0; c < 63; ++c) CE_DESC(a[cOE16[2 * c]], a[cOE16[2 * c + 1]]);
}
__device__ __attribute__((aligned(16))) const unsigned char kCand[64] = {0,4,8,12,16,20,32,36,51,80,112,160,224,255,255,255,1,5,9,13,17,21,33,48,64,81,113,176,240,255,255,255,2,6,10,14,18,22,34,49,65,96,128,192,255,255,255,255,3,7,11,15,19,23,35,50,66,97,144,208,255,255,255,255};
__device__ const unsigned char kPI[64] = {0,0,0,0,0,0,0,0,0,0,0,0,0,0,0,0,1,1,1,1,1,1,1,1,2,2,2,2,2,3,3,3,3,4,4,4,5,5,6,6,7,7,8,9,10,11,12,13,14,15,0,0,0,0,0,0,0,0,0,0,0,0,0,0};
__device__ const unsigned char kPJ[64] = {0,1,2,3,4,5,6,7,8,9,10,11,12,13,14,15,0,1,2,3,4,5,6,7,0,1,2,3,4,0,1,2,3,0,1,2,0,1,0,1,0,1,0,0,0,0,0,0,0,0,0,0,0,0,0,0,0,0,0,0,0,0,0,0};
constexpr unsigned char cPI[64] = {0,0,0,0,0,0,0,0,0,0,0,0,0,0,0,0,1,1,1,1,1,1,1,1,2,2,2,2,2,3,3,3,3,4,4,4,5,5,6,6,7,7,8,9,10,11,12,13,14,15,0,0,0,0,0,0,0,0,0,0,0,0,0,0};
constexpr unsigned char cPJ[64] = {0,1,2,3,4,5,6,7,8,9,10,11,12,13,14,15,0,1,2,3,4,5,6,7,0,1,2,3,4,0,1,2,3,0,1,2,0,1,0,1,0,1,0,0,0,0,0,0,0,0,0,0,0,0,0,0,0,0,0,0,0,0,0,0};

__device__ __forceinline__ void peer_scores_topk(const int tid, int* const sel_idx, float* const sel_g, float* const sel_su, const float* const SU, const float* const SV, const int head, const long trow0, unsigned char* lds, const int skbase, const int xlbase) {
    const int wid = tid >> 6, lane = tid & 63, fr = lane & 15, fq = lane >> 4;
    int* fl = (int*)(lds + xlbase);
    const int rowmine = 16 * wid + fr;
    int mine[2][16];
#pragma unroll
    for (int pp = 0; pp < 2; ++pp) {
        f32x4 sc[8];
#pragma unroll
        for (int n = 0; n < 8; ++n) sc[n] = (f32x4){0.f, 0.f, 0.f, 0.f};
#pragma unroll
        for (int kh = 0; kh < 2; ++kh) {
            const unsigned char* Ab = lds + (pp * 2 + kh) * 16384;
            const unsigned char* Bb = lds + skbase + (pp * 2 + kh) * 16384;
#pragma unroll
            for (int k = 0; k < 2; ++k) {
                const bf16x8 a = *(const bf16x8*)(Ab + lds_byte(rowmine, 32 * k + 8 * fq));
#pragma unroll
                for (int n = 0; n < 8; ++n) sc[n] = mfma16(*(const bf16x8*)(Bb + lds_byte(16 * n + fr, 32 * k + 8 * fq)), a, sc[n]);
            }
        }
        int LB[16];
#pragma unroll
        for (int n = 0; n < 4; ++n)
#pragma unroll
            for (int jj = 0; jj < 4; ++jj) {
                mine[pp][4 * n + jj] = ((int)sc[n][jj] & ~127) | (16 * n + 4 * fq + jj);
                LB[4 * n + jj] = ((int)sc[4 + n][jj] & ~127) | (64 + 16 * n + 4 * fq + jj);
            }
        oe_sort16(mine[pp]); oe_sort16(LB);
#pragma unroll
        for (int i = 0; i < 16; ++i) mine[pp][i] = max(mine[pp][i], LB[15 - i]);
        bitonic_merge16(mine[pp]);
#pragma unroll
        for (int lvl = 0; lvl < 2; ++lvl) {
            int bb[16];
#pragma unroll
            for (int i = 0; i < 16; ++i) bb[i] = lvl == 0 ? shx16(mine[pp][15 - i], fq & 1) : shx32(mine[pp][15 - i], fq >> 1);
#pragma unroll
            for (int i = 0; i < 16; ++i) mine[pp][i] = max(mine[pp][i], bb[i]);
            bitonic_merge16(mine[pp]);
        }
        if (fq == 0) {
#pragma unroll
            for (int i = 0; i < 16; ++i) fl[rowmine * 32 + pp * 16 + i] = mine[pp][i];
        }
    }
    int C[16];
    {
        const u32x4 cw = *(const u32x4*)(kCand + fq * 16);
#pragma unroll
        for (int slot = 0; slot < 13; ++slot) {
            const int code = (int)((cw[slot >> 2] >> (8 * (slot & 3))) & 255u);
            const int ka = fl[rowmine * 32 + (code >> 4)], kb = fl[rowmine * 32 + 16 + (code & 15)];
            const int sum = (ka & ~127) + (kb & ~127);
            C[slot] = code != 255 ? ((sum & ~255) | code) : (int)0x80000000;
        }
        C[13] = C[14] = C[15] = (int)0x80000000;
        oe_sort16(C);
#pragma unroll
        for (int lvl = 0; lvl < 2; ++lvl) {
            int bb[16];
#pragma unroll
            for (int i = 0; i < 16; ++i) bb[i] = lvl == 0 ? shx16(C[15 - i], fq & 1) : shx32(C[15 - i], fq >> 1);
#pragma unroll
            for (int i = 0; i < 16; ++i) C[i] = max(C[i], bb[i]);
            bitonic_merge16(C);
        }
    }
    int c4[4];
#pragma unroll
    for (int i = 0; i < 4; ++i) c4[i] = fq == 0 ? C[i] : fq == 1 ? C[4 + i] : fq == 2 ? C[8 + i] : C[12 + i];
    const int vmax = C[0] & ~255;
    float ev[4]; int eidx[4]; float esum = 0.f;
#pragma unroll
    for (int i = 0; i < 4; ++i) {
        ev[i] = __expf((float)((c4[i] & ~255) - vmax) * (1.0f / PEER_KEY_SCALE)); esum += ev[i];
        const int ai = fl[rowmine * 32 + ((c4[i] >> 4) & 15)] & 127, bj = fl[rowmine * 32 + 16 + (c4[i] & 15)] & 127;
        eidx[i] = ai * 128 + bj;
    }
    esum += __shfl_xor(esum, 16); esum += __shfl_xor(esum, 32);
    const float einv = 1.0f / esum;
    {
        const long t = trow0 + rowmine;
        const f32x4 svv = {SV[eidx[0]], SV[eidx[1]], SV[eidx[2]], SV[eidx[3]]}, suv = {SU[eidx[0]], SU[eidx[1]], SU[eidx[2]], SU[eidx[3]]};
        *(u32x4*)(sel_idx + t * 128 + head * 16 + 4 * fq) = (u32x4){(unsigned)eidx[0], (unsigned)eidx[1], (unsigned)eidx[2], (unsigned)eidx[3]};
        *(f32x4*)(sel_g + t * 128 + head * 16 + 4 * fq) = (f32x4){ev[0] * einv * svv[0], ev[1] * einv * svv[1], ev[2] * einv * svv[2], ev[3] * einv * svv[3]};
        *(f32x4*)(sel_su + t * 128 + head * 16 + 4 * fq) = suv;
    }
    lds_barrier();
}

struct PeerTile {
    static constexpr bool AFTER_DRAIN = true, PERM = false;
    const float* ssq; const bf16_t* sk; int* sel_idx; float* sel_g; float* sel_su; const float* SU; const float* SV; int tid_; unsigned char* lds;
    __device__ __forceinline__ void tile(f32x4 (&acc)[2][2][4][2], int pm, int head, int, int, int, int) const {
        int tid = tid_; asm volatile("" : "+v"(tid));
        const int wid = tid >> 6, lane = tid & 63, wr = wid >> 2, wc = wid & 3, fr = lane & 15, fq = lane >> 4;
        {
            const bf16_t* skh = sk + ((long)head * 2) * 128 * 128;
#pragma unroll
            for (int pp = 0; pp < 2; ++pp)
#pragma unroll
                for (int kh = 0; kh < 2; ++kh) stage_half(skh + (long)pp * 128 * 128, 0, 128, kh * 64, lds + 65536 + (pp * 2 + kh) * 16384, tid);
        }
        u32x2 qp[2][4][2][2];
        float rsv[2][4];
        {
            f32x4 part[2][4];
#pragma unroll
            for (int ai = 0; ai < 2; ++ai)
#pragma unroll
                for (int m = 0; m < 4; ++m) part[ai][m] = row_ssq_q(ssq, (long)pm * 256 + ai * 128 + 64 * wr + 16 * m + fr, fq);
#pragma unroll
            for (int ai = 0; ai < 2; ++ai)
#pragma unroll
                for (int m = 0; m < 4; ++m) rsv[ai][m] = row_rstd_q(part[ai][m]);
        }
#pragma unroll
        for (int ai = 0; ai < 2; ++ai)
#pragma unroll
            for (int m = 0; m < 4; ++m) {
                const float rs = rsv[ai][m];
#pragma unroll
                for (int bj = 0; bj < 2; ++bj)
#pragma unroll
                    for (int n = 0; n < 2; ++n) { const f32x4 v = acc[ai][bj][m][n] * rs; qp[ai][m][bj][n].x = pk_bf16(v[0], v[1]); qp[ai][m][bj][n].y = pk_bf16(v[2], v[3]); }
            }
        half(tid, qp[0], pm, head, 0, wr, wc, fr, fq);
        half(tid, qp[1], pm, head, 1, wr, wc, fr, fq);
    }
    __device__ __forceinline__ void half(const int tid, const u32x2 (&q)[4][2][2], int pm, int head, int ai, int wr, int wc, int fr, int fq) const {
#pragma unroll
        for (int m = 0; m < 4; ++m)
#pragma unroll
            for (int bj = 0; bj < 2; ++bj)
#pragma unroll
                for (int n = 0; n < 2; ++n)
                    *(u32x2*)(lds + (2 * bj + (wc >> 1)) * 16384 + lds_byte(64 * wr + 16 * m + fr, 32 * (wc & 1) + 16 * n + 4 * fq)) = q[m][bj][n];
        full_barrier();
        peer_scores_topk(tid, sel_idx, sel_g, sel_su, SU, SV, head, (long)pm * 256 + ai * 128, lds, 65536, 131072);
    }
};

__device__ __forceinline__ void copy_cache_shift(const Params& p, const int wid, const int lane, const int first, const int stride) {
    constexpr int NROWS = 2 * 128 * 124;
    for (int w0 = (first * 8 + wid) * 4; w0 < NROWS; w0 += stride * 32) {
        f32x4 kx[4], vx[4]; long off[4];
#pragma unroll
        for (int q = 0; q < 4; ++q) {
            const int w = w0 + q < NROWS ? w0 + q : NROWS - 1; const int jb = w / 124, c = w - jb * 124 + 4;
            off[q] = ((long)jb * 128 + c) * 256 + 4 * lane;
            kx[q] = __builtin_nontemporal_load((const f32x4*)(p.cache_k + off[q])); vx[q] = __builtin_nontemporal_load((const f32x4*)(p.cache_v + off[q]));
        }
#pragma unroll
        for (int q = 0; q < 4; ++q)
            if (w0 + q < NROWS) { __builtin_nontemporal_store(kx[q], (f32x4*)(p.out + O_KS + off[q] - 1024)); __builtin_nontemporal_store(vx[q], (f32x4*)(p.out + O_VS + off[q] - 1024)); }
    }
}

__device__ __forceinline__ void peerq_phase(const int wv, const Params& p, int layer, unsigned char* lds, const int gx, const int gt) {
    asm volatile("; ==== PHASE peerq");
    const int tid = opaque_tid(wv), wid = tid >> 6, lane = tid & 63, fr = lane & 15, fq = lane >> 4;
    const bf16_t* Bt = p.wq_t() + (long)layer * 2048 * 1024;
    const bool xmap = (gridDim.x & 7) == 0;
    const int G8 = (int)gridDim.x >> 3;
    for (int xr = 0; xr < (XPROBE == 3 ? 2 : 1); ++xr)
    for (int u = xmap ? gx * 64 + gt : (int)blockIdx.x; u < (xmap ? (gx + 1) * 64 : 512); u += (xmap ? G8 : (int)gridDim.x))
        gemm256_units(tid, (LAS unsigned char*)lds, p.hb(), Bt, 8, u, (int)gridDim.x, u + 1, PeerTile{p.ssq(), p.subk() + ((long)layer * 16) * 128 * 128, p.sel_idx(), p.sel_g(), p.sel_su(), p.su() + layer * 16384, p.sv() + layer * 16384, tid, lds});
    const int us0 = xmap ? (G8 - 1 - gt) * 8 + gx : (int)gridDim.x - 1 - (int)blockIdx.x;
    if (layer < 3) {
        const int nl = layer + 1;
        const int lo = (!(nl & 1) && xmap && (48 % G8) != 0) ? CVT_QKV_UNITS : 0;
        const int nidle = (int)gridDim.x - 32;
        if (nidle > 0) { if (us0 >= 32) convert_tables(p, wid, lane, nl, us0 - 32, nidle, lo, 1024); }
        else convert_tables(p, wid, lane, nl, (int)blockIdx.x, (int)gridDim.x, lo, 1024);
    }
    if (layer == 3) {
        const int nidle = (int)gridDim.x - 32;
        if (nidle > 0) { if (us0 >= 32) copy_cache_shift(p, wid, lane, us0 - 32, nidle); }
        else copy_cache_shift(p, wid, lane, (int)blockIdx.x, (int)gridDim.x);
    }
    for (int xr = 0; xr < (XPROBE == 4 ? 2 : 1); ++xr)
    for (int us = us0; us < 32; us += gridDim.x) {
        const int mt = 128 + (us >> 3), head = us & 7;
        f32x4 acc[4][4];
        gemm_kloop<2>(tid, p.hb(), (long)mt * 128, Bt, (long)head * 256, lds, acc);
        {
            const bf16_t* sk = p.subk() + ((long)(layer * 8 + head) * 2) * 128 * 128;
#pragma unroll
            for (int pp = 0; pp < 2; ++pp)
#pragma unroll
                for (int kh = 0; kh < 2; ++kh) stage_half(sk + (long)pp * 128 * 128, 0, 128, kh * 64, lds + 65536 + (pp * 2 + kh) * 16384, tid);
        }
        {
            const int wr = wid >> 2, wc = wid & 3;
            float rsv[4];
            {
                f32x4 part[4];
#pragma unroll
                for (int m = 0; m < 4; ++m) part[m] = row_ssq_q(p.ssq(), (long)mt * 128 + 64 * wr + 16 * m + fr, fq);
#pragma unroll
                for (int m = 0; m < 4; ++m) rsv[m] = row_rstd_q(part[m]);
            }
#pragma unroll
            for (int m = 0; m < 4; ++m) {
                const int r = 64 * wr + 16 * m + fr; const float rs = rsv[m];
#pragma unroll
                for (int n = 0; n < 4; ++n) { f32x4 v = acc[m][n] * rs; u32x2 w; w.x = pk_bf16(v[0], v[1]); w.y = pk_bf16(v[2], v[3]); *(u32x2*)(lds + wc * 16384 + lds_byte(r, 16 * n + 4 * fq)) = w; }
            }
        }
        full_barrier();
        peer_scores_topk(tid, p.sel_idx(), p.sel_g(), p.sel_su(), p.su() + layer * 16384, p.sv() + layer * 16384, head, (long)mt * 128, lds, 65536, 131072);
    }
}

template <int CTRL> __device__ __forceinline__ float dpp_add(float v) { return v + dpp_f<CTRL>(v); }

__device__ __forceinline__ void g1_phase(const int wv, const Params& p, int layer, unsigned char* lds, const int x, const int tgi) {
    asm volatile("; ==== PHASE g1");
    const int tid = opaque_tid(wv), wid = __builtin_amdgcn_readfirstlane(tid >> 6), lane = tid & 63, r = lane & 15, q = lane >> 4, g8 = lane >> 3, jj = lane & 7;
    const int ntg = gridDim.x >> 3;
    if (tgi >= ntg) return;
    unsigned char* const wl = lds + wid * 19200;
    int* const idxb = (int*)(wl + 16384); float* const xfb = (float*)(wl + 17408); float* const sqb = (float*)(wl + 18432); unsigned char* const xq = wl + 18944;
    const unsigned char* const ws = p.ws;
    const unsigned ubase = (unsigned)(WS_U8 + ((size_t)(layer * 8 + x) * 16384) * 128);
    const int pb = 2 * lane, pjj = pb >> 4, pi = (pb >> 2) & 3, pc = pb & 3;
    const f32x2 gf2 = *(const f32x2*)(p.g_ffn + layer * 1024 + 256 * pi + 32 * x + 4 * pjj + pc) * 8.0f;
    const int ts = ntg * 8, t0 = tgi * 8 + wid;
#define G1_DMA4(src, dst) __builtin_amdgcn_global_load_lds((const unsigned*)(src), (unsigned*)(dst), 4, 0, 0)
#define G1_DMA16(src, dst) __builtin_amdgcn_global_load_lds((const unsigned*)(src), (unsigned*)(dst), 16, 0, 0)
#define G1_WAITV(n) asm volatile("s_waitcnt vmcnt(" #n ")" ::: "memory")
    auto meta = [&](int t, int buf) {
        const int tc = t < T ? t : T - 1;
        G1_DMA4(ws + ((unsigned)WS_SELI + (unsigned)(tc * 128 + lane) * 4u), (unsigned char*)(idxb + buf * 128));
        G1_DMA4(ws + ((unsigned)WS_SELI + (unsigned)(tc * 128 + 64 + lane) * 4u), (unsigned char*)(idxb + buf * 128 + 64));
        G1_DMA4(ws + ((unsigned)WS_HB + (unsigned)(tc * 1024 + 256 * (lane >> 4) + 32 * x + 2 * (lane & 15)) * 2u), (unsigned char*)(xfb + buf * 128));
        G1_DMA4(ws + ((unsigned)WS_SSQ + (unsigned)(tc * 16 + (lane & 15)) * 4u), (unsigned char*)(sqb + buf * 64));
    };
    auto prep = [&](int buf, i32x8& xb) {
        const f32x4 s0 = *(const f32x4*)(sqb + buf * 64), s1 = *(const f32x4*)(sqb + buf * 64 + 4), s2 = *(const f32x4*)(sqb + buf * 64 + 8), s3 = *(const f32x4*)(sqb + buf * 64 + 12);
        const float ssum = ((s0[0] + s0[1]) + (s0[2] + s0[3])) + ((s1[0] + s1[1]) + (s1[2] + s1[3])) + ((s2[0] + s2[1]) + (s2[2] + s2[3])) + ((s3[0] + s3[1]) + (s3[2] + s3[3]));
        const float rs = rsqrtf(ssum * (1.0f / 1024.0f) + EPS);
        const unsigned xw = *(const unsigned*)((const unsigned char*)(xfb + buf * 128) + (32 * pi + 4 * pjj + pc) * 2);
        const float v0 = fminf(fmaxf(bflo(xw) * gf2[0] * rs, -440.f), 440.f), v1 = fminf(fmaxf(bfhi(xw) * gf2[1] * rs, -440.f), 440.f);
        const int ph = __builtin_amdgcn_cvt_pk_fp8_f32(v0, v1, 0, false);
        const f32x2 d = __builtin_amdgcn_cvt_pk_f32_fp8(ph, false);
        const int pl = __builtin_amdgcn_cvt_pk_fp8_f32(v0 - d[0], v1 - d[1], 0, false);
        *(unsigned short*)(xq + pb) = (unsigned short)ph; *(unsigned short*)(xq + 128 + pb) = (unsigned short)pl;
        asm volatile("s_waitcnt lgkmcnt(0)" ::: "memory");
        { const unsigned char* xs = xq + 128 * (r & 1) + 32 * q; const u32x4 h0 = *(const u32x4*)xs, h1 = *(const u32x4*)(xs + 16);
          xb = (i32x8){(int)h0.x, (int)h0.y, (int)h0.z, (int)h0.w, (int)h1.x, (int)h1.y, (int)h1.z, (int)h1.w}; }
        asm volatile("s_waitcnt lgkmcnt(0)" ::: "memory");
    };
    auto lines_q = [&](int buf, int qt) {
        const int* ib = idxb + buf * 128 + 32 * qt;
#pragma unroll
        for (int m = 0; m < 4; ++m) {
            const int row = 8 * m + g8;
            const unsigned off = ubase + (unsigned)ib[row] * 128u + (unsigned)((jj ^ ((row >> 1) & 7)) * 16);
            G1_DMA16(ws + off, wl + qt * 4096 + m * 1024);
        }
    };
    auto frags_q = [&](int qt, i32x8 (&a)[2]) {
        const unsigned char* hb = wl + qt * 4096;
#pragma unroll
        for (int b = 0; b < 2; ++b) {
            const int row = 16 * b + r, f = (row >> 1) & 7;
            const u32x4 lo = *(const u32x4*)(hb + row * 128 + (((2 * q) ^ f) * 16)), hi = *(const u32x4*)(hb + row * 128 + (((2 * q + 1) ^ f) * 16));
            a[b] = (i32x8){(int)lo.x, (int)lo.y, (int)lo.z, (int)lo.w, (int)hi.x, (int)hi.y, (int)hi.z, (int)hi.w};
        }
        asm volatile("s_waitcnt lgkmcnt(0)" ::: "memory");
    };
    auto compute_q = [&](int qt, const i32x8 (&a)[2], const i32x8& xb, f32x4& keep) {
#pragma unroll
        for (int b = 0; b < 2; ++b) {
            f32x4 c = __builtin_amdgcn_mfma_scale_f32_16x16x128_f8f6f4(a[b], xb, (f32x4){0.f, 0.f, 0.f, 0.f}, 0, 0, 0, 0x7f7f7f7f, 0, 0x7f7f7f7f);
            asm("" : "+v"(c) : "v"(a[b]), "v"(xb));
            if (qt == 0 && b == 0) keep = c;
            else {
                const bool mine = (r >> 1) == 2 * qt + b;
#pragma unroll
                for (int e = 0; e < 4; ++e) keep[e] = mine ? c[e] : keep[e];
            }
        }
    };
    auto finish = [&](int t, const f32x4 keep) {
        const unsigned dst = t < T ? (unsigned)WS_PART + (unsigned)((t * 8 + x) * 128 + 16 * (r >> 1) + 4 * q) * 2u : (unsigned)WS_DMY + (unsigned)(lane * 16);
        f32x4 kk;
#pragma unroll
        for (int e = 0; e < 4; ++e) kk[e] = (keep[e] + dpp_f<0xB1>(keep[e])) * 0.125f;
        u32x2 w; w.x = pk_bf16(kk[0], kk[1]); w.y = pk_bf16(kk[2], kk[3]);
        if ((r & 1) == 0) *(u32x2*)(const_cast<unsigned char*>(ws) + dst) = w;
    };
    i32x8 xbA, xbB, fa[2]; f32x4 keep;
    meta(t0, 0); G1_WAITV(0); prep(0, xbA);
    meta(t0 + ts, 1); lines_q(0, 0); lines_q(0, 1); lines_q(0, 2); lines_q(0, 3); keep[0] = keep[1] = keep[2] = keep[3] = gf2[0]; finish(T, keep);
    for (int ta = t0; ta < T; ta += 2 * ts) {
        const int tb = ta + ts;
        meta(ta + 2 * ts, 0);
#pragma unroll
        for (int qt = 0; qt < 4; ++qt) {
            G1_WAITV(16);
            frags_q(qt, fa);
            if (qt == 0) prep(1, xbB);
            lines_q(1, qt);
            compute_q(qt, fa, xbA, keep);
        }
        finish(ta, keep);
        meta(tb + 2 * ts, 1);
#pragma unroll
        for (int qt = 0; qt < 4; ++qt) {
            G1_WAITV(16);
            frags_q(qt, fa);
            if (qt == 0) prep(0, xbA);
            lines_q(0, qt);
            compute_q(qt, fa, xbB, keep);
        }
        finish(tb, keep);
    }
    G1_WAITV(0);
#undef G1_DMA4
#undef G1_DMA16
#undef G1_WAITV
}

__device__ __forceinline__ void g15_phase(const int wv, const Params& p, int layer, float* wout) {
    asm volatile("; ==== PHASE g15");
    const int tid = opaque_tid(wv), wid = tid >> 6, lane = tid & 63;
    const long ts = (long)gridDim.x * 8;
    const unsigned* part = (const unsigned*)(p.ws + WS_PART);
    for (long tb = (long)blockIdx.x * 8 + wid; tb < T; tb += 3 * ts) {
        unsigned pw[3][8]; f32x2 gk[3], su[3];
#pragma unroll
        for (int q = 0; q < 3; ++q) {
            const long t = tb + q * ts, tc = t < T ? t : T - 1;
#pragma unroll
            for (int x = 0; x < 8; ++x) pw[q][x] = __builtin_nontemporal_load(part + ((long)tc * 8 + x) * 64 + lane);
            gk[q] = *(const f32x2*)(p.sel_g() + tc * 128 + 2 * lane); su[q] = *(const f32x2*)(p.sel_su() + tc * 128 + 2 * lane);
        }
#pragma unroll
        for (int q = 0; q < 3; ++q) {
            const long t = tb + q * ts;
            float s0 = 0.f, s1 = 0.f;
#pragma unroll
            for (int x = 0; x < 8; ++x) { s0 += bflo(pw[q][x]); s1 += bfhi(pw[q][x]); }
            f32x2 o;
            { const float hv = s0 * su[q][0]; o[0] = gk[q][0] * (0.5f * hv * (1.0f + erff(hv * 0.70710678118654752f))); }
            { const float hv = s1 * su[q][1]; o[1] = gk[q][1] * (0.5f * hv * (1.0f + erff(hv * 0.70710678118654752f))); }
            if (t < T) *(f32x2*)(wout + t * 128 + 2 * lane) = o;
        }
    }
}

struct G2Meta { int i0, i1; float w0, w1; unsigned hold; };
__device__ __forceinline__ void g2_phase(const int wv, const Params& p, int layer, unsigned char* lds, const bool dry, const int x, const int tgi) {
    asm volatile("; ==== PHASE g2");
    unsigned char* const ws = p.ws;
    const unsigned hbo = dry ? (unsigned)(WS_DMY + (size_t)T * 4096) : (unsigned)WS_HB, sqo = dry ? (unsigned)(WS_DMY + (size_t)T * 6144) : (unsigned)WS_SSQ;
    const int tid = opaque_tid(wv), wid = __builtin_amdgcn_readfirstlane(tid >> 6), lane = tid & 63, g = lane >> 3, jj = lane & 7;
    const int ntg = gridDim.x >> 3;
    if (tgi >= ntg) return;
    int* wbase = (int*)lds + wid * 512;
    const unsigned voff = (unsigned)(WS_V8 + ((size_t)(layer * 8 + x) * 16384) * 128) + (unsigned)jj * 16u;
    const bool b0 = g & 1, b1 = (g >> 1) & 1, b2 = (g >> 2) & 1;
    const int dd = 256 * (2 * (int)b1 + (int)b2) + 32 * x + 4 * jj + 2 * (int)b0;
    const int ts = ntg * 8, t0 = tgi * 8 + wid;
    auto load_meta = [&](int t, G2Meta& m) {
        const int tc = t < T ? t : T - 1;
        const unsigned so = (unsigned)(tc * 128 + lane) * 4u;
        m.i0 = *(const int*)(ws + ((unsigned)WS_SELI + so)); m.i1 = *(const int*)(ws + ((unsigned)WS_SELI + so + 256u));
        m.w0 = *(const float*)(ws + ((unsigned)WS_SELG + so)); m.w1 = *(const float*)(ws + ((unsigned)WS_SELG + so + 256u));
        m.hold = *(const unsigned*)(ws + ((unsigned)WS_HB + (unsigned)(tc * 1024 + dd) * 2u));
    };
    auto write_lds = [&](const G2Meta& m, int buf) {
        int* w = wbase + buf * 256; float* wf = (float*)(w + 128);
        w[lane] = m.i0; w[64 + lane] = m.i1; wf[lane] = m.w0; wf[64 + lane] = m.w1;
        asm volatile("s_waitcnt lgkmcnt(0)" ::: "memory");
    };
    auto issue = [&](int buf, int hf, u32x4 (&ln)[8]) {
        const int* w = wbase + buf * 256 + 64 * hf;
#pragma unroll
        for (int q = 0; q < 8; ++q) { const unsigned off = (unsigned)w[8 * q + g] * 128u + voff; ln[q] = *(const u32x4*)(ws + off); }
    };
    auto finish = [&](int t, const f32x2 (&y)[8], const unsigned hold) {
        float z[8], zz[4], r[2];
#pragma unroll
        for (int q = 0; q < 8; ++q) { const float ya = y[q >> 1][q & 1], yb = y[4 + (q >> 1)][q & 1];
            const auto sw = __builtin_amdgcn_permlane16_swap(__float_as_uint(ya), __float_as_uint(yb), false, false); const unsigned s0 = sw[0], s1 = sw[1];
            z[q] = __uint_as_float(s0) + __uint_as_float(s1); }
#pragma unroll
        for (int q = 0; q < 4; ++q) { const auto sw = __builtin_amdgcn_permlane32_swap(__float_as_uint(z[q]), __float_as_uint(z[4 + q]), false, false); const unsigned s0 = sw[0], s1 = sw[1];
            zz[q] = __uint_as_float(s0) + __uint_as_float(s1); }
#pragma unroll
        for (int q = 0; q < 2; ++q) { const float kp = b0 ? zz[2 + q] : zz[q], sd = b0 ? zz[q] : zz[2 + q]; r[q] = kp + dpp_f<0x128>(sd); }
        const f32x2 hn = {bflo(hold) + r[0], bfhi(hold) + r[1]};
        const float ss = wave_sum(hn[0] * hn[0] + hn[1] * hn[1]);
        if (t < T) {
            *(unsigned*)(ws + (hbo + (unsigned)(t * 1024 + dd) * 2u)) = pk_bf16(hn[0], hn[1]);
            if (lane == 0) { *(float*)(ws + (sqo + (unsigned)(t * 16 + x) * 4u)) = ss; *(float*)(ws + (sqo + (unsigned)(t * 16 + 8 + x) * 4u)) = 0.f; }
        }
    };
    auto compute_roll = [&](int bufc, int hf, int bufn, u32x4 (&ln)[8], f32x2 (&y)[8]) {
        const float* wf = (const float*)(wbase + bufc * 256 + 128 + 64 * hf);
        const int* wn = wbase + bufn * 256 + 64 * hf;
#pragma unroll
        for (int m = 0; m < 8; ++m) {
            const float wk = wf[8 * m + g]; const f32x2 wk2 = {wk, wk};
            u32x4 lw = ln[m];
            asm volatile("" : "+v"(lw) : "v"(y[0]), "v"(y[7]));
            { const unsigned off = (unsigned)wn[8 * m + g] * 128u + voff; ln[m] = *(const u32x4*)(ws + off); }
#pragma unroll
            for (int i = 0; i < 4; ++i) {
                const f32x2 lo = __builtin_amdgcn_cvt_pk_f32_fp8((int)lw[i], false), hi = __builtin_amdgcn_cvt_pk_f32_fp8((int)lw[i], true);
                y[2 * i] = __builtin_elementwise_fma(wk2, lo, y[2 * i]); y[2 * i + 1] = __builtin_elementwise_fma(wk2, hi, y[2 * i + 1]);
            }
        }
    };
    G2Meta mA, mB; u32x4 H0[8], H1[8]; unsigned hoA, hoB; f32x2 y[8];
    load_meta(t0, mA); write_lds(mA, 0); hoA = mA.hold; issue(0, 0, H0); issue(0, 1, H1);
    load_meta(t0 + ts, mB); write_lds(mB, 1); hoB = mB.hold;
    for (int ta = t0; ta < T; ta += 2 * ts) {
        const int tb = ta + ts;
        load_meta(ta + 2 * ts, mA);
#pragma unroll
        for (int q = 0; q < 8; ++q) y[q] = (f32x2){0.f, 0.f};
        __builtin_amdgcn_sched_barrier(0);
        compute_roll(0, 0, 1, H0, y);
        __builtin_amdgcn_sched_barrier(0);
        compute_roll(0, 1, 1, H1, y);
        __builtin_amdgcn_sched_barrier(0);
        finish(ta, y, hoA);
        write_lds(mA, 0); hoA = mA.hold;
        load_meta(tb + 2 * ts, mB);
#pragma unroll
        for (int q = 0; q < 8; ++q) y[q] = (f32x2){0.f, 0.f};
        __builtin_amdgcn_sched_barrier(0);
        compute_roll(1, 0, 0, H0, y);
        __builtin_amdgcn_sched_barrier(0);
        compute_roll(1, 1, 0, H1, y);
        __builtin_amdgcn_sched_barrier(0);
        finish(tb, y, hoB);
        write_lds(mB, 1); hoB = mB.hold;
    }
}

__device__ __forceinline__ void final_phase(const int wv, const Params& p) {
    asm volatile("; ==== PHASE final");
    const int tid = opaque_tid(wv), wid = __builtin_amdgcn_readfirstlane(tid >> 6), lane = tid & 63;
    f32x4 gf[4];
#pragma unroll
    for (int i = 0; i < 4; ++i) gf[i] = *(const f32x4*)(p.g_final + 256 * i + 4 * lane);
    for (long t0 = (long)blockIdx.x * 8 + wid; t0 < T; t0 += (long)gridDim.x * 16) {
        const long t1 = t0 + (long)gridDim.x * 8; const bool two = t1 < T; const long t1c = two ? t1 : t0;
        u32x2 h0[4], h1[4];
#pragma unroll
        for (int i = 0; i < 4; ++i) { h0[i] = *(const u32x2*)(p.hb() + t0 * 1024 + 256 * i + 4 * lane); h1[i] = *(const u32x2*)(p.hb() + t1c * 1024 + 256 * i + 4 * lane); }
        const float rs0 = row_rstd(p.ssq(), t0), rs1 = row_rstd(p.ssq(), t1c);
        float* d0 = t0 < TP ? p.out + O_YP + t0 * 1024 : p.out + O_YS + (t0 - TP) * 1024;
        float* d1 = t1c < TP ? p.out + O_YP + t1c * 1024 : p.out + O_YS + (t1c - TP) * 1024;
#pragma unroll
        for (int i = 0; i < 4; ++i) __builtin_nontemporal_store((f32x4){bflo(h0[i].x), bfhi(h0[i].x), bflo(h0[i].y), bfhi(h0[i].y)} * gf[i] * rs0, (f32x4*)(d0 + 256 * i + 4 * lane));
        if (two) {
#pragma unroll
            for (int i = 0; i < 4; ++i) __builtin_nontemporal_store((f32x4){bflo(h1[i].x), bfhi(h1[i].x), bflo(h1[i].y), bfhi(h1[i].y)} * gf[i] * rs1, (f32x4*)(d1 + 256 * i + 4 * lane));
        }
    }
}

#define XB_TMO      128
#define XB_XCNT(j)  (256  + 64 * (j))
#define XB_XSUB(j)  (1280 + 64 * (j))
#define XB_XGEN(j)  (2304 + 64 * (j))
#define XB_TOP      3328
#define XB_TOPGEN   3392
#define XCD_BAR_WORDS 3456
#define XB_SPIN_CAP (1u << 22)
__device__ __forceinline__ unsigned xb_ld(unsigned* p)              { return __hip_atomic_load(p, __ATOMIC_RELAXED, __HIP_MEMORY_SCOPE_AGENT); }
__device__ __forceinline__ unsigned xb_add(unsigned* p, unsigned v) { return __hip_atomic_fetch_add(p, v, __ATOMIC_RELAXED, __HIP_MEMORY_SCOPE_AGENT); }
__device__ __forceinline__ unsigned xb_xcc_id() { return (unsigned)__builtin_amdgcn_s_getreg((3 << 11) | 20) & 0xFu; }
#define XB_SPIN(cond, bar) do { unsigned _sp = 0; while (cond) { __builtin_amdgcn_s_sleep(1); \
    if ((++_sp & 255u) == 0u) { if (xb_ld(&(bar)[XB_TMO])) break; if (_sp > XB_SPIN_CAP) { atomicAdd(&(bar)[XB_TMO], 1u); break; } } } } while (0)
struct XcdBarrier { unsigned* bar; unsigned x, nloc, nx; };
__device__ __forceinline__ unsigned xcd_barrier_post(XcdBarrier& b, unsigned* bar) {
    b.bar = bar; b.x = xb_xcc_id(); b.nloc = 0u; b.nx = 0u;
    unsigned rank = 0u;
    if (threadIdx.x == 0) rank = xb_add(&bar[XB_XCNT(b.x)], 1u);
    return rank;
}
__device__ __forceinline__ void xcd_barrier_complete(unsigned* bar, unsigned x, unsigned& nloc, unsigned& nx) {
    const unsigned G = gridDim.x;
    unsigned sum, cnt, mine, sp = 0u;
    for (;;) {
        sum = 0u; cnt = 0u; mine = 0u;
#pragma unroll
        for (unsigned j = 0; j < 16; ++j) { const unsigned c = xb_ld(&bar[XB_XCNT(j)]); sum += c; cnt += (c > 0u) ? 1u : 0u; mine = (j == x) ? c : mine; }
        if (sum == G) break;
        __builtin_amdgcn_s_sleep(1);
        if ((++sp & 255u) == 0u) { if (xb_ld(&bar[XB_TMO])) break; if (sp > XB_SPIN_CAP) { atomicAdd(&bar[XB_TMO], 1u); break; } }
    }
    nloc = mine > 0u ? mine : 1u; nx = cnt > 0u ? cnt : 1u;
}
__device__ __forceinline__ void xcd_barrier(XcdBarrier& b, const int wv) {
    const bool t0 = wv == 0 && lane_id() == 0;
    asm volatile("s_waitcnt vmcnt(0)" ::: "memory");
    __syncthreads();
    if (b.nloc == 0u) {
        unsigned nl = 0u, nxx = 0u;
        if (t0) xcd_barrier_complete(b.bar, b.x, nl, nxx);
        b.nloc = __builtin_amdgcn_readfirstlane(nl); b.nx = __builtin_amdgcn_readfirstlane(nxx);
    }
    if (t0) {
        unsigned* bar = b.bar;
        __builtin_amdgcn_s_waitcnt(0);
        const unsigned nloc = b.nloc, nx = b.nx;
        const unsigned old = xb_add(&bar[XB_XSUB(b.x)], 1u);
        const unsigned gen = old / nloc;
        if (old + 1u == (gen + 1u) * nloc) {
            __builtin_amdgcn_fence(__ATOMIC_RELEASE, "agent");
            asm volatile("s_waitcnt vmcnt(0)" ::: "memory");
            const unsigned og = xb_add(&bar[XB_TOP], 1u);
            const unsigned tg = og / nx;
            if (og + 1u == (tg + 1u) * nx) xb_add(&bar[XB_TOPGEN], 1u);
            else XB_SPIN(xb_ld(&bar[XB_TOPGEN]) == tg, bar);
            __builtin_amdgcn_fence(__ATOMIC_ACQUIRE, "agent");
            xb_add(&bar[XB_XGEN(b.x)], 1u);
            asm volatile("s_waitcnt vmcnt(0)" ::: "memory");
        } else {
            XB_SPIN(xb_ld(&bar[XB_XGEN(b.x)]) == gen, bar);
            __builtin_amdgcn_fence(__ATOMIC_ACQUIRE, "agent");
            asm volatile("s_waitcnt vmcnt(0)" ::: "memory");
        }
    }
    __syncthreads();
}

__global__ void __launch_bounds__(NTHREADS) mega(Params p_arg) {
    __shared__ __attribute__((aligned(16))) unsigned char lds[LDS_BYTES];
    cg::grid_group grid = cg::this_grid();
    const int wv = __builtin_amdgcn_readfirstlane((int)threadIdx.x >> 6);
    XcdBarrier xb; const unsigned rank0 = xcd_barrier_post(xb, p_arg.bar());
    if (threadIdx.x == 0) *(volatile unsigned*)lds = rank0;
    __syncthreads();
    const int myrank = __builtin_amdgcn_readfirstlane((int)*(volatile unsigned*)lds);
    __syncthreads();
    int gx = (int)(blockIdx.x & 7), gt = (int)(blockIdx.x >> 3);
    const int phase_lo = p_arg.phase_lo, phase_hi = p_arg.phase_hi;
    if (phase_lo > 1000000) grid.sync();
    for (int ph = phase_lo; ph < phase_hi; ++ph) {
        if (ph == phase_lo + 1) {
            xcd_barrier(xb, wv);
            bool regular = (gridDim.x & 7) == 0;
#pragma unroll
            for (unsigned jx = 0; jx < 16; ++jx) { const unsigned c = xb_ld(&p_arg.bar()[XB_XCNT(jx)]); regular = regular && (c == (jx < 8 ? gridDim.x >> 3 : 0u)); }
            if (regular) { gx = (int)xb.x; gt = myrank; }
        } else if (ph > phase_lo) xcd_barrier(xb, wv);
        const Params& p = p_arg;
        const int layer = (ph - 1) / 7, sub = ph == 0 ? 7 : ph == NPHASES - 1 ? 8 : (ph - 1) % 7, j = layer >> 1;
        const bool isconv = layer & 1;
        const int reps = ((DUPMASK >> sub) & 1) ? 2 : 1;
        for (int rep = 0; rep < reps; ++rep) {
            if (rep) xcd_barrier(xb, wv);
            if (sub == 7) prep_phase(wv, p, lds);
            else if (sub == 8) final_phase(wv, p);
            else if (sub == 0) {
                if (!isconv) gemm_phase(wv, p.hb(), p.wqkv_t() + (long)j * 1536 * 1024, 6, EpiQKV{p, j}, lds, gx, gt);
                else gemm_phase(wv, p.hb(), p.win_t() + (long)j * 3072 * 1024, 12, EpiWin{p, j}, lds, gx, gt);
            } else if (sub == 1) {
                if (!isconv) attn_phase(wv, p, j, lds); else convz_phase(wv, p, j);
            } else if (sub == 2) {
                const bool dry = (DUPMASK & 4) && rep == 0;
                EpiRes er{p.hb(), dry ? (bf16_t*)(p.dmy() + (long)T * 1024) : p.hb(), dry ? p.dmy() + (long)T * 1536 : p.ssq()};
                gemm_phase(wv, p.o(), (isconv ? p.wout_t() : p.wo_t()) + (long)j * 1024 * 1024, 4, er, lds, gx, gt);
            } else if (sub == 3) peerq_phase(wv, p, layer, lds, gx, gt);
            else if (sub == 4) g1_phase(wv, p, layer, lds, gx, gt);
            else if (sub == 5) g15_phase(wv, p, layer, ((DUPMASK & 32) && rep == 0) ? p.dmy() + (long)T * 1552 : p.sel_g());
            else g2_phase(wv, p, layer, lds, (DUPMASK & 64) && rep == 0, gx, gt);
        }
    }
}

extern "C" void kernel_launch(void* const* d_in, const int* in_sizes, int n_in, void* d_out, int out_size, void* d_ws, size_t ws_size, hipStream_t stream) {
    Params p{};
    const float* const* in = (const float* const*)d_in;
    p.x_prompt = in[0]; p.x_sample = in[1]; p.cache_k = in[2]; p.cache_v = in[3]; p.state_conv = in[4]; p.g_mix = in[5]; p.g_ffn = in[6]; p.g_final = in[7]; p.rel_bias = in[8];
    p.w_qkv = in[9]; p.sinks = in[10]; p.w_o = in[11]; p.w_in = in[12]; p.conv_w = in[13]; p.w_out = in[14]; p.w_q = in[15]; p.sub_keys = in[16]; p.peer_u = in[17]; p.peer_v = in[18];
    p.out = (float*)d_out;
    p.ws = (unsigned char*)d_ws;
    if (ws_size < WS_END) fprintf(stderr, "workspace too small: %zu < %zu\n", ws_size, (size_t)WS_END);
    static int grid_blocks = 0;
    if (!grid_blocks) {
        int dev = 0, cus = 0, per_cu = 0;
        hipGetDevice(&dev);
        hipDeviceGetAttribute(&cus, hipDeviceAttributeMultiprocessorCount, dev);
        hipOccupancyMaxActiveBlocksPerMultiprocessor(&per_cu, mega, NTHREADS, 0);
        if (per_cu > 1) per_cu = 1;
        grid_blocks = cus * per_cu;
        if (grid_blocks <= 0) grid_blocks = 256;
    }
    hipMemsetAsync(p.ws + WS_BAR, 0, XCD_BAR_WORDS * 4, stream);
#if ONE_LAUNCH
    p.phase_lo = 0; p.phase_hi = NPHASES;
    void* args[] = {&p};
    hipError_t e = hipLaunchCooperativeKernel((void*)mega, dim3(grid_blocks), dim3(NTHREADS), args, 0, stream);
    if (e != hipSuccess) fprintf(stderr, "cooperative launch failed: %s (grid %d)\n", hipGetErrorString(e), grid_blocks);
#else
    for (int ph = 0; ph < NPHASES; ++ph) {
        p.phase_lo = ph; p.phase_hi = ph + 1;
        hipLaunchKernelGGL(mega, dim3(grid_blocks), dim3(NTHREADS), 0, stream, p);
    }
#endif
}
```

Baseline: 2.681 ms.

## Deepen prefetch pipelines across prep, conv, attn and PEER phases; float key sorting

Several unrelated changes land together. The weight-tile conversion loop goes to triple buffering with the gain vector prefetched, the conv loop is software-pipelined with double buffers, and the QKV epilogue row context is fetched for both halves up front. Relative-bias values are preloaded per thread in attention, and the PEER index and weight lists are loaded into registers ahead of the DMA and compute steps. The product-key scores switch from a fixed-point integer scale to order-preserving float encoding, and the barrier spin sleep gets longer. The extra register pressure may lower occupancy, and the sleep change may add barrier latency.

```diff
diff --git a/kernel.hip b/kernel.hip
--- a/kernel.hip
+++ b/kernel.hip
@@ -20,7 +20,6 @@
 #endif
 #ifndef ONE_LAUNCH
 #define ONE_LAUNCH 1
-#define PEER_KEY_SCALE 1048576.0f
 #define CVT_QKV_UNITS 512
 #endif
 
@@ -223,16 +222,18 @@
     v -= 512;
     { int l = v / 512, r = v % 512; d = TileDesc{p.w_q + (long)l * 1024 * 2048, 2048, (r / 32) * 64, (r % 32) * 64, p.wq_t() + (long)l * 2048 * 1024, p.g_ffn + l * 1024, 1.f, 0}; return d; }
 }
-__device__ __forceinline__ void tile_load(const int tid, const TileDesc& d, f32x4 (&x)[2]) {
+__device__ __forceinline__ void tile_load(const int tid, const TileDesc& d, f32x4 (&x)[4]) {
 #pragma unroll
     for (int i = 0; i < 2; ++i) { const int idx = tid + 512 * i, k = idx >> 4, n4 = idx & 15; x[i] = __builtin_nontemporal_load((const f32x4*)(d.W + (long)(d.k0 + k) * d.ldw + d.n0 + n4 * 4)); }
-}
-__device__ __forceinline__ void tile_finish(const int tid, const TileDesc& d, const f32x4 (&x)[2], float* tile) {
+    const int kq = tid >> 6;
+    x[2] = *(const f32x4*)(d.gs + d.k0 + 8 * kq); x[3] = *(const f32x4*)(d.gs + d.k0 + 8 * kq + 4);
+}
+__device__ __forceinline__ void tile_finish(const int tid, const TileDesc& d, const f32x4 (&x)[4], float* tile) {
 #pragma unroll
     for (int i = 0; i < 2; ++i) { const int idx = tid + 512 * i, k = idx >> 4, n4 = idx & 15; *(f32x4*)(tile + k * 68 + n4 * 4) = x[i]; }
     __syncthreads();
     const int nl = tid & 63, kq = tid >> 6;
-    const f32x4 g0 = *(const f32x4*)(d.gs + d.k0 + 8 * kq), g1 = *(const f32x4*)(d.gs + d.k0 + 8 * kq + 4);
+    const f32x4 g0 = x[2], g1 = x[3];
     float v[8];
 #pragma unroll
     for (int i = 0; i < 8; ++i) { const float g = (i < 4 ? g0[i] : g1[i - 4]) * d.hasg + (1.0f - d.hasg); v[i] = tile[(8 * kq + i) * 68 + nl] * g; }
@@ -277,18 +278,24 @@
     const int G = gridDim.x; int B = blockIdx.x; asm volatile("" : "+s"(B));
     float* tile = (float*)lds;
     if (B < 5376) {
-        TileDesc dc = tile_desc(p, B); f32x4 xc[2]; tile_load(tid, dc, xc);
-        for (int u = B; u < 5376; u += G) {
-            const int un = u + G < 5376 ? u + G : u;
-            const TileDesc dn = tile_desc(p, un); f32x4 xn[2]; tile_load(tid, dn, xn);
+        auto clampu = [&](int u) { return u < 5376 ? u : B; };
+        TileDesc da = tile_desc(p, B), db = tile_desc(p, clampu(B + G)), dc = da;
+        f32x4 xa[4], xb[4], xc[4];
+        tile_load(tid, da, xa); tile_load(tid, db, xb);
+        for (int u = B; u < 5376; u += 3 * G) {
+            dc = tile_desc(p, clampu(u + 2 * G)); tile_load(tid, dc, xc);
+            tile_finish(tid, da, xa, tile);
+            if (u + G >= 5376) break;
+            da = tile_desc(p, clampu(u + 3 * G)); tile_load(tid, da, xa);
+            tile_finish(tid, db, xb, tile);
+            if (u + 2 * G >= 5376) break;
+            db = tile_desc(p, clampu(u + 4 * G)); tile_load(tid, db, xb);
             tile_finish(tid, dc, xc, tile);
-            dc = dn; xc[0] = xn[0]; xc[1] = xn[1];
         }
     }
     for (int u = B; u < 256; u += G) {
         long e = (long)u * 4096 + tid * 8;
         f32x4 a = __builtin_nontemporal_load((const f32x4*)(p.sub_keys + e)), b = __builtin_nontemporal_load((const f32x4*)(p.sub_keys + e + 4));
-        a = a * PEER_KEY_SCALE; b = b * PEER_KEY_SCALE;
         u32x4 w; w.x = pk_bf16(a[0], a[1]); w.y = pk_bf16(a[2], a[3]); w.z = pk_bf16(b[0], b[1]); w.w = pk_bf16(b[2], b[3]);
         *(u32x4*)(p.subk() + e) = w;
     }
@@ -424,6 +431,26 @@
     static constexpr bool AFTER_DRAIN = false, PERM = true;
     const Epi& E;
     __device__ __forceinline__ void tile(f32x4 (&acc)[2][2][4][2], int pm, int pn, int wr, int wc, int fr, int fq) const {
+        if constexpr (Epi::LIGHT_CTX) {
+            typename Epi::Ctx ctx[2][4];
+#pragma unroll
+            for (int ai = 0; ai < 2; ++ai)
+#pragma unroll
+                for (int m = 0; m < 4; ++m) E.row_fetch(ctx[ai][m], (long)pm * 256 + ai * 128 + wr * 64 + m * 16 + fr, fq);
+#pragma unroll
+            for (int ai = 0; ai < 2; ++ai)
+#pragma unroll
+                for (int m = 0; m < 4; ++m) E.row_begin(ctx[ai][m], (long)pm * 256 + ai * 128 + wr * 64 + m * 16 + fr, fq);
+#pragma unroll
+            for (int ai = 0; ai < 2; ++ai)
+#pragma unroll
+                for (int m = 0; m < 4; ++m) {
+                    const long row = (long)pm * 256 + ai * 128 + wr * 64 + m * 16 + fr;
+#pragma unroll
+                    for (int bj = 0; bj < 2; ++bj) E.pair8(ctx[ai][m], bj, row, pn * 256 + bj * 128 + wc * 32 + 8 * fq, acc[ai][bj][m][0], acc[ai][bj][m][1]);
+                    E.row_end(ctx[ai][m], row, pn * 4 + wc, fq);
+                }
+        } else {
 #pragma unroll
         for (int ai = 0; ai < 2; ++ai) {
             typename Epi::Ctx ctx[4];
@@ -443,6 +470,7 @@
                 for (int bj = 0; bj < 2; ++bj) E.pair8(ctx[m], bj, row, pn * 256 + bj * 128 + wc * 32 + 8 * fq, acc[ai][bj][m][0], acc[ai][bj][m][1]);
                 E.row_end(ctx[m], row, pn * 4 + wc, fq);
             }
+        }
         }
         asm volatile("s_waitcnt vmcnt(0)" ::: "memory");
     }
@@ -515,7 +543,7 @@
 }
 
 struct EpiQKV {
-    static constexpr bool IDEMPOTENT = true, CONVERT = true;
+    static constexpr bool IDEMPOTENT = true, CONVERT = true, LIGHT_CTX = true;
     const Params& p; int j;
     struct Ctx { float rs; int ko, vo; f32x4 part; };
     __device__ __forceinline__ void row_fetch(Ctx& c, long row, int fq) const { c.part = row_ssq_q(p.ssq(), row, fq); }
@@ -538,7 +566,7 @@
 };
 
 struct EpiRes {
-    static constexpr bool IDEMPOTENT = false, CONVERT = false;
+    static constexpr bool IDEMPOTENT = false, CONVERT = false, LIGHT_CTX = false;
     const bf16_t* hin; bf16_t* hbout; float* ssqout;
     struct Ctx { float ss; u32x4 hw[2]; };
     __device__ __forceinline__ void row_fetch(Ctx&, long, int) const {}
@@ -558,7 +586,7 @@
 };
 
 struct EpiWin {
-    static constexpr bool IDEMPOTENT = true, CONVERT = false;
+    static constexpr bool IDEMPOTENT = true, CONVERT = false, LIGHT_CTX = false;
     const Params& p; int j;
     struct Ctx { float rs; int co; f32x4 part; };
     __device__ __forceinline__ void row_fetch(Ctx& c, long row, int fq) const { c.part = row_ssq_q(p.ssq(), row, fq); }
@@ -799,7 +827,8 @@
     asm volatile("; ==== PHASE attn");
     const int tid = opaque_tid(wv), wid = tid >> 6, lane = tid & 63, fr = lane & 15, fq = lane >> 4;
     int bid = blockIdx.x; asm volatile("" : "+s"(bid));
-    u32x4 kreg[4], vreg[4];
+    u32x4 kreg[4], vreg[4]; float rbv;
+    const int bkt = kBucket[tid & 127];
     auto kv_load = [&](int u) {
         const int b = u >> 7, n = (u >> 2) & 31, kvh = u & 3;
         {   const int row = tid >> 1, half = tid & 1;
@@ -814,6 +843,7 @@
             const u32x4* src = (const u32x4*)(p.v() + (ok ? tok : 0) * 256 + kvh * 64 + dp * 32);
 #pragma unroll
             for (int i = 0; i < 4; ++i) { const u32x4 w = src[i]; vreg[i] = ok ? w : w ^ w; } }
+        rbv = p.rel_bias[bkt * 16 + kvh * 4 + (tid >> 7)];
     };
     if (bid < 512) kv_load(bid);
     int u = bid;
@@ -836,7 +866,7 @@
 #pragma unroll
                     for (int e = 0; e < 4; ++e) { dst[(2 * e) * 264] = (bf16_t)(w[e] & 0xffffu); dst[(2 * e + 1) * 264] = (bf16_t)(w[e] >> 16); }
                 } }
-            { const int hl = tid >> 7, dist = tid & 127; btab[hl * 128 + dist] = p.rel_bias[kBucket[dist] * 16 + kvh * 4 + hl] * 1.44269504f; }
+            { const int hl = tid >> 7, dist = tid & 127; btab[hl * 128 + dist] = rbv * 1.44269504f; }
             lds_barrier();
             if (u + (int)gridDim.x < 512) kv_load(u + (int)gridDim.x);
             const float sink = p.sinks[j * 16 + head] * 1.44269504f;
@@ -898,7 +928,7 @@
                 *(bf16_t*)(lds + kl * 44544 + c * 144 + d * 2) = 0;
                 *(bf16_t*)(lds + kl * 44544 + 23040 + d * 336 + c * 2) = 0;
             }
-            for (int e = tid; e < 1024; e += NTHREADS) { const int hl = e >> 7, dist = e & 127; btab[e] = p.rel_bias[kBucket[dist] * 16 + kvp * 8 + hl]; }
+            for (int e = tid; e < 1024; e += NTHREADS) { const int hl = e >> 7; btab[e] = p.rel_bias[bkt * 16 + kvp * 8 + hl]; }
             lds_barrier();
             if (wid < 2) {
                 const int kl = wid, kvh = 2 * kvp + kl, g = fr >> 2, jt = fr & 3, head = kvh * 4 + g;
@@ -925,8 +955,7 @@
 #pragma unroll
     for (int i = 0; i < 8; ++i) { w0[i] = cw[c8 + i]; w1[i] = cw[1024 + c8 + i]; w2[i] = cw[2048 + c8 + i]; }
     const long S = (long)gridDim.x * 4;
-    for (long t0 = (long)blockIdx.x * 4 + (tid >> 7); t0 < TP; t0 += 4 * S) {
-        u32x4 bw[4], u0[4], r1[4], r2[4];
+    auto cz_load = [&](long t0, u32x4 (&bw)[4], u32x4 (&u0)[4], u32x4 (&r1)[4], u32x4 (&r2)[4]) {
 #pragma unroll
         for (int q = 0; q < 4; ++q) {
             const long t = t0 + q * S, tc = t < TP ? t : TP - 1; const int s = (int)(tc & 4095);
@@ -935,6 +964,8 @@
             r1[q] = *(const u32x4*)(p.ub() + (tc - (s >= 1 ? 1 : 0)) * 1024 + c8);
             r2[q] = *(const u32x4*)(p.ub() + (tc - (s >= 2 ? 2 : 0)) * 1024 + c8);
         }
+    };
+    auto cz_comp = [&](long t0, const u32x4 (&bw)[4], const u32x4 (&u0)[4], const u32x4 (&r1)[4], const u32x4 (&r2)[4]) {
 #pragma unroll
         for (int q = 0; q < 4; ++q) {
             const long t = t0 + q * S;
@@ -953,6 +984,26 @@
                 *(u32x4*)(p.o() + t * 1024 + c8) = w;
             }
         }
+    };
+    {
+        long t0 = (long)blockIdx.x * 4 + (tid >> 7);
+        if (t0 < TP) {
+            u32x4 bA[4], uA[4], pA[4], qA[4], bB[4], uB[4], pB[4], qB[4];
+            cz_load(t0, bA, uA, pA, qA);
+            for (;;) {
+                const long tn = t0 + 4 * S;
+                if (tn < TP) cz_load(tn, bB, uB, pB, qB);
+                __builtin_amdgcn_sched_barrier(0);
+                cz_comp(t0, bA, uA, pA, qA);
+                if (tn >= TP) break;
+                const long tn2 = tn + 4 * S;
+                if (tn2 < TP) cz_load(tn2, bA, uA, pA, qA);
+                __builtin_amdgcn_sched_barrier(0);
+                cz_comp(tn, bB, uB, pB, qB);
+                if (tn2 >= TP) break;
+                t0 = tn2;
+            }
+        }
     }
     for (long t = (long)TP + (long)blockIdx.x * 4 + (tid >> 7); t < T; t += (long)gridDim.x * 4) {
         u32x4 bw = *(const u32x4*)(p.bg() + t * 1024 + c8);
@@ -1029,6 +1080,8 @@
     const int wid = tid >> 6, lane = tid & 63, fr = lane & 15, fq = lane >> 4;
     int* fl = (int*)(lds + xlbase);
     const int rowmine = 16 * wid + fr;
+    const u32x4 cw = *(const u32x4*)(kCand + fq * 16);
+    __builtin_amdgcn_sched_barrier(0);
     int mine[2][16];
 #pragma unroll
     for (int pp = 0; pp < 2; ++pp) {
@@ -1051,8 +1104,8 @@
         for (int n = 0; n < 4; ++n)
 #pragma unroll
             for (int jj = 0; jj < 4; ++jj) {
-                mine[pp][4 * n + jj] = ((int)sc[n][jj] & ~127) | (16 * n + 4 * fq + jj);
-                LB[4 * n + jj] = ((int)sc[4 + n][jj] & ~127) | (64 + 16 * n + 4 * fq + jj);
+                mine[pp][4 * n + jj] = (f2sort(sc[n][jj]) & ~127) | (16 * n + 4 * fq + jj);
+                LB[4 * n + jj] = (f2sort(sc[4 + n][jj]) & ~127) | (64 + 16 * n + 4 * fq + jj);
             }
         oe_sort16(mine[pp]); oe_sort16(LB);
 #pragma unroll
@@ -1074,13 +1127,12 @@
     }
     int C[16];
     {
-        const u32x4 cw = *(const u32x4*)(kCand + fq * 16);
 #pragma unroll
         for (int slot = 0; slot < 13; ++slot) {
             const int code = (int)((cw[slot >> 2] >> (8 * (slot & 3))) & 255u);
             const int ka = fl[rowmine * 32 + (code >> 4)], kb = fl[rowmine * 32 + 16 + (code & 15)];
-            const int sum = (ka & ~127) + (kb & ~127);
-            C[slot] = code != 255 ? ((sum & ~255) | code) : (int)0x80000000;
+            const float sum = sort2f(ka & ~127) + sort2f(kb & ~127);
+            C[slot] = code != 255 ? ((f2sort(sum) & ~255) | code) : (int)0x80000000;
         }
         C[13] = C[14] = C[15] = (int)0x80000000;
         oe_sort16(C);
@@ -1097,11 +1149,11 @@
     int c4[4];
 #pragma unroll
     for (int i = 0; i < 4; ++i) c4[i] = fq == 0 ? C[i] : fq == 1 ? C[4 + i] : fq == 2 ? C[8 + i] : C[12 + i];
-    const int vmax = C[0] & ~255;
+    const float vmax = sort2f(C[0] & ~255);
     float ev[4]; int eidx[4]; float esum = 0.f;
 #pragma unroll
     for (int i = 0; i < 4; ++i) {
-        ev[i] = __expf((float)((c4[i] & ~255) - vmax) * (1.0f / PEER_KEY_SCALE)); esum += ev[i];
+        ev[i] = __expf(sort2f(c4[i] & ~255) - vmax); esum += ev[i];
         const int ai = fl[rowmine * 32 + ((c4[i] >> 4) & 15)] & 127, bj = fl[rowmine * 32 + 16 + (c4[i] & 15)] & 127;
         eidx[i] = ai * 128 + bj;
     }
@@ -1280,15 +1332,20 @@
           xb = (i32x8){(int)h0.x, (int)h0.y, (int)h0.z, (int)h0.w, (int)h1.x, (int)h1.y, (int)h1.z, (int)h1.w}; }
         asm volatile("s_waitcnt lgkmcnt(0)" ::: "memory");
     };
-    auto lines_q = [&](int buf, int qt) {
+    auto idx_q = [&](int buf, int qt, unsigned (&raw)[4]) {
         const int* ib = idxb + buf * 128 + 32 * qt;
+#pragma unroll
+        for (int m = 0; m < 4; ++m) raw[m] = (unsigned)ib[8 * m + g8];
+    };
+    auto dma_q = [&](int qt, const unsigned (&raw)[4]) {
 #pragma unroll
         for (int m = 0; m < 4; ++m) {
             const int row = 8 * m + g8;
-            const unsigned off = ubase + (unsigned)ib[row] * 128u + (unsigned)((jj ^ ((row >> 1) & 7)) * 16);
+            const unsigned off = ubase + raw[m] * 128u + (unsigned)((jj ^ ((row >> 1) & 7)) * 16);
             G1_DMA16(ws + off, wl + qt * 4096 + m * 1024);
         }
     };
+    auto lines_q = [&](int buf, int qt) { unsigned off[4]; idx_q(buf, qt, off); dma_q(qt, off); };
     auto frags_q = [&](int qt, i32x8 (&a)[2]) {
         const unsigned char* hb = wl + qt * 4096;
 #pragma unroll
@@ -1329,9 +1386,10 @@
 #pragma unroll
         for (int qt = 0; qt < 4; ++qt) {
             G1_WAITV(16);
+            unsigned ofs[4]; idx_q(1, qt, ofs);
             frags_q(qt, fa);
+            dma_q(qt, ofs);
             if (qt == 0) prep(1, xbB);
-            lines_q(1, qt);
             compute_q(qt, fa, xbA, keep);
         }
         finish(ta, keep);
@@ -1339,9 +1397,10 @@
 #pragma unroll
         for (int qt = 0; qt < 4; ++qt) {
             G1_WAITV(16);
+            unsigned ofs[4]; idx_q(0, qt, ofs);
             frags_q(qt, fa);
+            dma_q(qt, ofs);
             if (qt == 0) prep(0, xbA);
-            lines_q(0, qt);
             compute_q(qt, fa, xbB, keep);
         }
         finish(tb, keep);
@@ -1428,15 +1487,23 @@
             if (lane == 0) { *(float*)(ws + (sqo + (unsigned)(t * 16 + x) * 4u)) = ss; *(float*)(ws + (sqo + (unsigned)(t * 16 + 8 + x) * 4u)) = 0.f; }
         }
     };
-    auto compute_roll = [&](int bufc, int hf, int bufn, u32x4 (&ln)[8], f32x2 (&y)[8]) {
-        const float* wf = (const float*)(wbase + bufc * 256 + 128 + 64 * hf);
-        const int* wn = wbase + bufn * 256 + 64 * hf;
+    auto lds_lists = [&](int bufc, int bufn, float (&wks)[16], unsigned (&ids)[16]) {
+        const float* wf = (const float*)(wbase + bufc * 256 + 128);
+        const int* wn = wbase + bufn * 256;
+#pragma unroll
+        for (int m = 0; m < 16; ++m) { wks[m] = wf[8 * m + g]; ids[m] = (unsigned)wn[8 * m + g]; }
+        asm volatile("s_waitcnt lgkmcnt(0)" : "+v"(wks[0]), "+v"(wks[1]), "+v"(wks[2]), "+v"(wks[3]), "+v"(wks[4]), "+v"(wks[5]), "+v"(wks[6]), "+v"(wks[7]),
+                                                "+v"(wks[8]), "+v"(wks[9]), "+v"(wks[10]), "+v"(wks[11]), "+v"(wks[12]), "+v"(wks[13]), "+v"(wks[14]), "+v"(wks[15]) :: "memory");
+        asm volatile("" : "+v"(ids[0]), "+v"(ids[1]), "+v"(ids[2]), "+v"(ids[3]), "+v"(ids[4]), "+v"(ids[5]), "+v"(ids[6]), "+v"(ids[7]),
+                          "+v"(ids[8]), "+v"(ids[9]), "+v"(ids[10]), "+v"(ids[11]), "+v"(ids[12]), "+v"(ids[13]), "+v"(ids[14]), "+v"(ids[15]) :: "memory");
+    };
+    auto compute_roll = [&](int hf, const float (&wks)[16], const unsigned (&ids)[16], u32x4 (&ln)[8], f32x2 (&y)[8]) {
 #pragma unroll
         for (int m = 0; m < 8; ++m) {
-            const float wk = wf[8 * m + g]; const f32x2 wk2 = {wk, wk};
+            const float wk = wks[8 * hf + m]; const f32x2 wk2 = {wk, wk};
             u32x4 lw = ln[m];
             asm volatile("" : "+v"(lw) : "v"(y[0]), "v"(y[7]));
-            { const unsigned off = (unsigned)wn[8 * m + g] * 128u + voff; ln[m] = *(const u32x4*)(ws + off); }
+            { const unsigned off = ids[8 * hf + m] * 128u + voff; ln[m] = *(const u32x4*)(ws + off); }
 #pragma unroll
             for (int i = 0; i < 4; ++i) {
                 const f32x2 lo = __builtin_amdgcn_cvt_pk_f32_fp8((int)lw[i], false), hi = __builtin_amdgcn_cvt_pk_f32_fp8((int)lw[i], true);
@@ -1452,20 +1519,23 @@
         load_meta(ta + 2 * ts, mA);
 #pragma unroll
         for (int q = 0; q < 8; ++q) y[q] = (f32x2){0.f, 0.f};
+        float wks[16]; unsigned ids[16];
+        lds_lists(0, 1, wks, ids);
         __builtin_amdgcn_sched_barrier(0);
-        compute_roll(0, 0, 1, H0, y);
+        compute_roll(0, wks, ids, H0, y);
         __builtin_amdgcn_sched_barrier(0);
-        compute_roll(0, 1, 1, H1, y);
+        compute_roll(1, wks, ids, H1, y);
         __builtin_amdgcn_sched_barrier(0);
         finish(ta, y, hoA);
         write_lds(mA, 0); hoA = mA.hold;
         load_meta(tb + 2 * ts, mB);
 #pragma unroll
         for (int q = 0; q < 8; ++q) y[q] = (f32x2){0.f, 0.f};
+        lds_lists(1, 0, wks, ids);
         __builtin_amdgcn_sched_barrier(0);
-        compute_roll(1, 0, 0, H0, y);
+        compute_roll(0, wks, ids, H0, y);
         __builtin_amdgcn_sched_barrier(0);
-        compute_roll(1, 1, 0, H1, y);
+        compute_roll(1, wks, ids, H1, y);
         __builtin_amdgcn_sched_barrier(0);
         finish(tb, y, hoB);
         write_lds(mB, 1); hoB = mB.hold;
@@ -1506,7 +1576,7 @@
 __device__ __forceinline__ unsigned xb_ld(unsigned* p)              { return __hip_atomic_load(p, __ATOMIC_RELAXED, __HIP_MEMORY_SCOPE_AGENT); }
 __device__ __forceinline__ unsigned xb_add(unsigned* p, unsigned v) { return __hip_atomic_fetch_add(p, v, __ATOMIC_RELAXED, __HIP_MEMORY_SCOPE_AGENT); }
 __device__ __forceinline__ unsigned xb_xcc_id() { return (unsigned)__builtin_amdgcn_s_getreg((3 << 11) | 20) & 0xFu; }
-#define XB_SPIN(cond, bar) do { unsigned _sp = 0; while (cond) { __builtin_amdgcn_s_sleep(1); \
+#define XB_SPIN(cond, bar) do { unsigned _sp = 0; while (cond) { __builtin_amdgcn_s_sleep(6); \
     if ((++_sp & 255u) == 0u) { if (xb_ld(&(bar)[XB_TMO])) break; if (_sp > XB_SPIN_CAP) { atomicAdd(&(bar)[XB_TMO], 1u); break; } } } } while (0)
 struct XcdBarrier { unsigned* bar; unsigned x, nloc, nx; };
 __device__ __forceinline__ unsigned xcd_barrier_post(XcdBarrier& b, unsigned* bar) {
```

Result: faster. 2.597 ms (-3.1%).
